# Performance work log

Measured on AMD Instinct MI355X. Metric: run time of the kernel, lower is better.

## Reference

```python
"""One inference step of a hybrid diffusion / flow-matching trunk (DEPTH layers, shared weights).

Layer pattern: even layers = one sub-layer with two parallel head groups sharing one combined input
projection and one output projection: (A) short gated depthwise width-3 centred convolution and (B)
multi-head latent attention (low-rank compressed KV + decoupled 2-D axial rotary key). Odd layers = one
sub-layer with (C) chunked spatial-gating MLP (gMLP, 128-position chunks, one 128x128 mixing matrix per
head group). Every branch is widened Mamba-block style with a SiLU gate path. Pre-RMSNorm + adaLN
(shift, scale, gate from SiLU(cond)), plain residual adds, final RMSNorm.

Context tokens are modulated by c_ctx and read only context tokens; latent tokens are modulated by c and
read, in the attention layers, all cached context keys plus all latent keys in one softmax.

Inputs:
  x_prompt  (BATCH, SEQ, D_MODEL)            context tokens of new requests
  x_sample  (DEC_BATCH, DEC_SEQ, D_MODEL)    noisy latent tokens (grid width GRID_W)
  cache_ckv (DEC_BATCH, N_MLA_LAYERS, PAST_LEN, KV_LORA)  normalised compressed context KV latents
  cache_kpe (DEC_BATCH, N_MLA_LAYERS, PAST_LEN, QK_ROPE)  context decoupled rotary keys (no position)
  c (DEC_BATCH, D_MODEL), c_ctx (D_MODEL,), weights.
Output tuple:
  (y_prompt  (BATCH, SEQ, D_MODEL),
   y_sample  (DEC_BATCH, DEC_SEQ, D_MODEL),
   new_ckv   (BATCH, N_MLA_LAYERS, SEQ, KV_LORA),
   new_kpe   (BATCH, N_MLA_LAYERS, SEQ, QK_ROPE))
"""
import jax, jax.numpy as jnp
from jax import lax

D_MODEL = 2048
BATCH = 16
SEQ = 256
DEPTH = 4
DEC_BATCH = 8
DEC_SEQ = 4096
PAST_LEN = 512

GRID_W = 64
N_MLA_LAYERS = (DEPTH + 1) // 2
N_SG_LAYERS = DEPTH // 2
EPS = 1e-6
CONV_WIDTH = 2048
MLA_HEADS = 16
QK_NOPE = 128
QK_ROPE = 64
V_HEAD = 128
Q_LORA = 512
KV_LORA = 512
ROPE_BASE = 10000.0
Q_BLOCK = 128
MLA_WIDTH = MLA_HEADS * V_HEAD
CHUNK = 128
SG_WIDTH = 4096
SG_GROUPS = 16
EVEN_IN = 4 * CONV_WIDTH + Q_LORA + KV_LORA + QK_ROPE + MLA_WIDTH
EVEN_SPLITS = (CONV_WIDTH, 2 * CONV_WIDTH, 3 * CONV_WIDTH, 4 * CONV_WIDTH,
               4 * CONV_WIDTH + Q_LORA, 4 * CONV_WIDTH + Q_LORA + KV_LORA,
               4 * CONV_WIDTH + Q_LORA + KV_LORA + QK_ROPE)
EVEN_MIX = CONV_WIDTH + MLA_WIDTH
ODD_IN = 3 * SG_WIDTH


F32 = jnp.float32


def rmsnorm(x, g):
    x32 = x.astype(F32)
    y = x32 * lax.rsqrt(jnp.mean(x32 * x32, axis=-1, keepdims=True) + EPS) * g.astype(F32)
    return y.astype(x.dtype)


def layernorm(x, g, b):
    x32 = x.astype(F32)
    mu = jnp.mean(x32, axis=-1, keepdims=True)
    xc = x32 - mu
    var = jnp.mean(xc * xc, axis=-1, keepdims=True)
    return (xc * lax.rsqrt(var + EPS) * g.astype(F32) + b.astype(F32)).astype(x.dtype)


def ada_mod(cond, w, b):
    m = jax.nn.silu(cond) @ w + b
    return jnp.split(m[:, None, :], 3, axis=-1)


def dwconv3(x, w):
    xp = jnp.pad(x, ((0, 0), (1, 1), (0, 0)))
    return xp[:, :-2] * w[0] + xp[:, 1:-1] * w[1] + xp[:, 2:] * w[2]


def axial_rope_tables(n):
    rows = n // GRID_W
    row = jnp.repeat(jnp.arange(rows, dtype=F32), GRID_W)
    col = jnp.tile(jnp.arange(GRID_W, dtype=F32), rows)
    n_freq = QK_ROPE // 4
    inv = ROPE_BASE ** (-jnp.arange(n_freq, dtype=F32) / n_freq)
    ar = row[:, None] * inv
    ac = col[:, None] * inv
    ang = jnp.concatenate([ar, ar, ac, ac], axis=-1)
    return jnp.cos(ang), jnp.sin(ang)


def apply_rope(x, cos, sin):
    xr = x.reshape(x.shape[:-1] + (2, 2, QK_ROPE // 4))
    rot = jnp.stack([-xr[..., 1, :], xr[..., 0, :]], axis=-2).reshape(x.shape)
    return (x.astype(F32) * cos + rot.astype(F32) * sin).astype(x.dtype)


def mla_attend(q_nope, q_pe, k_nope, k_pe, v):
    bsz, n, h, _ = q_nope.shape
    nb = n // Q_BLOCK
    qn = q_nope.reshape(bsz, nb, Q_BLOCK, h, QK_NOPE).transpose(1, 0, 2, 3, 4)
    qp = q_pe.reshape(bsz, nb, Q_BLOCK, h, QK_ROPE).transpose(1, 0, 2, 3, 4)
    scale = (QK_NOPE + QK_ROPE) ** -0.5

    def block(args):
        qn_b, qp_b = args
        s = (jnp.einsum('bqhd,bkhd->bhqk', qn_b, k_nope, preferred_element_type=F32)
             + jnp.einsum('bqhr,bkr->bhqk', qp_b, k_pe, preferred_element_type=F32))
        p = jax.nn.softmax(s * scale, axis=-1)
        return jnp.einsum('bhqk,bkhd->bqhd', p.astype(v.dtype), v)

    o = lax.map(block, (qn, qp))
    return o.transpose(1, 0, 2, 3, 4).reshape(bsz, n, h * V_HEAD)


def even_mixer(h, w_in, conv_w, q_norm_g, w_qb, kv_norm_g, w_kvb, w_out, rope, ctx):
    bsz, n, _ = h.shape
    cb, cc, cx, cg, q_a, ckv_raw, kpe, mg = jnp.split(h @ w_in, EVEN_SPLITS, axis=-1)
    y_conv = cb * dwconv3(cc * cx, conv_w) * jax.nn.silu(cg)
    q = (rmsnorm(q_a, q_norm_g) @ w_qb).reshape(bsz, n, MLA_HEADS, QK_NOPE + QK_ROPE)
    q_nope, q_pe = q[..., :QK_NOPE], q[..., QK_NOPE:]
    ckv = rmsnorm(ckv_raw, kv_norm_g)
    if rope is None:
        kpe_keys = kpe
    else:
        cos, sin = rope
        q_pe = apply_rope(q_pe, cos[:, None, :], sin[:, None, :])
        kpe_keys = apply_rope(kpe, cos, sin)
    if ctx is None:
        ckv_all, kpe_all = ckv, kpe_keys
    else:
        ckv_all = jnp.concatenate([ctx[0], ckv], axis=1)
        kpe_all = jnp.concatenate([ctx[1], kpe_keys], axis=1)
    kv = (ckv_all @ w_kvb).reshape(bsz, ckv_all.shape[1], MLA_HEADS, QK_NOPE + V_HEAD)
    k_nope, v = kv[..., :QK_NOPE], kv[..., QK_NOPE:]
    y_att = mla_attend(q_nope, q_pe, k_nope, kpe_all, v) * jax.nn.silu(mg)
    out = jnp.concatenate([y_conv, y_att], axis=-1) @ w_out
    return out, ckv, kpe


def odd_mixer(h, w_in, ln_g, ln_b, w_s, b_s, w_out):
    bsz, n, _ = h.shape
    u, v, g = jnp.split(h @ w_in, 3, axis=-1)
    v = layernorm(v, ln_g, ln_b)
    vc = v.reshape(bsz, n // CHUNK, CHUNK, SG_GROUPS, SG_WIDTH // SG_GROUPS)
    vs = jnp.einsum('gpq,bcqgd->bcpgd', w_s, vc) + b_s.T[:, :, None]
    y = u * vs.reshape(bsz, n, SG_WIDTH) * jax.nn.silu(g)
    return y @ w_out


def trunk(x, cond, rope, cache_ckv, cache_kpe, norm_g, w_ada, b_ada,
          e_w_in, e_conv_w, e_q_norm_g, e_w_qb, e_kv_norm_g, e_w_kvb, e_w_out,
          o_w_in, o_ln_g, o_ln_b, o_w_s, o_b_s, o_w_out, final_g):
    ckvs, kpes = [], []
    for l in range(DEPTH):
        shift, scale, gate = ada_mod(cond, w_ada[l], b_ada[l])
        h = rmsnorm(x, norm_g[l]) * (1 + scale) + shift
        i = l // 2
        if l % 2 == 0:
            ctx = None if cache_ckv is None else (cache_ckv[:, i], cache_kpe[:, i])
            out, ckv, kpe = even_mixer(h, e_w_in[i], e_conv_w[i], e_q_norm_g[i], e_w_qb[i],
                                       e_kv_norm_g[i], e_w_kvb[i], e_w_out[i], rope, ctx)
            ckvs.append(ckv)
            kpes.append(kpe)
        else:
            out = odd_mixer(h, o_w_in[i], o_ln_g[i], o_ln_b[i], o_w_s[i], o_b_s[i], o_w_out[i])
        x = x + gate * out
    return rmsnorm(x, final_g), ckvs, kpes


def setup_inputs(seed: int = 0) -> dict:
    key = jax.random.key(seed)
    ks = jax.random.split(key, 24)
    nrm = jax.random.normal
    D = D_MODEL
    return {
        'x_prompt': nrm(ks[0], (BATCH, SEQ, D), F32),
        'x_sample': nrm(ks[1], (DEC_BATCH, DEC_SEQ, D), F32),
        'cache_ckv': nrm(ks[2], (DEC_BATCH, N_MLA_LAYERS, PAST_LEN, KV_LORA), F32),
        'cache_kpe': nrm(ks[3], (DEC_BATCH, N_MLA_LAYERS, PAST_LEN, QK_ROPE), F32),
        'c': nrm(ks[4], (DEC_BATCH, D), F32),
        'c_ctx': nrm(ks[5], (D,), F32),
        'norm_g': 1.0 + 0.02 * nrm(ks[6], (DEPTH, D), F32),
        'w_ada': nrm(ks[7], (DEPTH, D, 3 * D), F32) * D ** -0.5,
        'b_ada': 0.02 * nrm(ks[8], (DEPTH, 3 * D), F32),
        'e_w_in': nrm(ks[9], (N_MLA_LAYERS, D, EVEN_IN), F32) * D ** -0.5,
        'e_conv_w': nrm(ks[10], (N_MLA_LAYERS, 3, CONV_WIDTH), F32) * 3 ** -0.5,
        'e_q_norm_g': 1.0 + 0.02 * nrm(ks[11], (N_MLA_LAYERS, Q_LORA), F32),
        'e_w_qb': nrm(ks[12], (N_MLA_LAYERS, Q_LORA, MLA_HEADS * (QK_NOPE + QK_ROPE)), F32) * Q_LORA ** -0.5,
        'e_kv_norm_g': 1.0 + 0.02 * nrm(ks[13], (N_MLA_LAYERS, KV_LORA), F32),
        'e_w_kvb': nrm(ks[14], (N_MLA_LAYERS, KV_LORA, MLA_HEADS * (QK_NOPE + V_HEAD)), F32) * KV_LORA ** -0.5,
        'e_w_out': nrm(ks[15], (N_MLA_LAYERS, EVEN_MIX, D), F32) * EVEN_MIX ** -0.5,
        'o_w_in': nrm(ks[16], (N_SG_LAYERS, D, ODD_IN), F32) * D ** -0.5,
        'o_ln_g': 1.0 + 0.02 * nrm(ks[17], (N_SG_LAYERS, SG_WIDTH), F32),
        'o_ln_b': 0.02 * nrm(ks[18], (N_SG_LAYERS, SG_WIDTH), F32),
        'o_w_s': nrm(ks[19], (N_SG_LAYERS, SG_GROUPS, CHUNK, CHUNK), F32) * CHUNK ** -0.5,
        'o_b_s': 1.0 + 0.1 * nrm(ks[20], (N_SG_LAYERS, SG_GROUPS, CHUNK), F32),
        'o_w_out': nrm(ks[21], (N_SG_LAYERS, SG_WIDTH, D), F32) * SG_WIDTH ** -0.5,
        'final_g': 1.0 + 0.02 * nrm(ks[22], (D,), F32),
    }


def reference(x_prompt, x_sample, cache_ckv, cache_kpe, c, c_ctx, norm_g, w_ada, b_ada,
              e_w_in, e_conv_w, e_q_norm_g, e_w_qb, e_kv_norm_g, e_w_kvb, e_w_out,
              o_w_in, o_ln_g, o_ln_b, o_w_s, o_b_s, o_w_out, final_g):
    y_prompt, ckvs, kpes = trunk(x_prompt, c_ctx[None, :], None, None, None, norm_g, w_ada, b_ada,
                                 e_w_in, e_conv_w, e_q_norm_g, e_w_qb, e_kv_norm_g, e_w_kvb, e_w_out,
                                 o_w_in, o_ln_g, o_ln_b, o_w_s, o_b_s, o_w_out, final_g)
    new_ckv = jnp.stack(ckvs, axis=1)
    new_kpe = jnp.stack(kpes, axis=1)
    rope = axial_rope_tables(x_sample.shape[1])
    y_sample, _, _ = trunk(x_sample, c, rope, cache_ckv, cache_kpe, norm_g, w_ada, b_ada,
                           e_w_in, e_conv_w, e_q_norm_g, e_w_qb, e_kv_norm_g, e_w_kvb, e_w_out,
                           o_w_in, o_ln_g, o_ln_b, o_w_s, o_b_s, o_w_out, final_g)
    return (y_prompt, y_sample, new_ckv, new_kpe)
```

## Files before the change

kernel.hip:

```cpp
#include <hip/hip_runtime.h>
#include <cstdio>
#include <cstdint>
namespace pg8 {
#define PG8_LAS __attribute__((address_space(3)))
typedef unsigned short bf16_t;
typedef short bf16x8 __attribute__((ext_vector_type(8)));
typedef float f32x4 __attribute__((ext_vector_type(4)));
typedef unsigned u32x4 __attribute__((ext_vector_type(4)));
constexpr int BM = 256, BK = 64, HALF = 128, HTB = HALF * BK * 2  , STAGE_BYTES = 8 * HTB, NXCD = 8, WGM = 8;

__host__ __device__ __forceinline__ int lds_byte(int r, int c) { const int st = (r >> 4) * 2 + (c >> 5), rr = r & 15, cc = c & 31, ob = rr * 64 + cc * 2; return st * 1024 + (ob ^ (((ob >> 9) & 1) << 5)); }
__host__ __device__ __forceinline__ void stage_rc(int b, int& R, int& C) { const int st = b / 1024, sb = b % 1024, swz = sb ^ (((sb >> 9) & 1) << 5); R = (st >> 1) * 16 + swz / 64; C = (st & 1) * 32 + (swz % 64) / 2; }
__host__ __device__ __forceinline__ int perm32(int rho) { const int n = rho >> 4, i = rho & 15; return 8 * (i >> 2) + 4 * n + (i & 3); }

struct Unit { int pm, pn; };
struct Gemm { const bf16_t* A; const bf16_t* Bt; int M, N, K; };

struct StaticOrder {
    int nM, nN, nwg, G, c; unsigned q8, r8, nig, mnig;
    __host__ __device__ void init(int M, int N, int G_, int c_) { nM = M / BM; nN = N / BM; nwg = nM * nN; G = G_; c = c_; q8 = (unsigned)nwg / NXCD; r8 = (unsigned)nwg % NXCD; nig = (unsigned)(WGM * nN);
        mnig = (unsigned)((0x100000000ull + nig - 1) / nig); }
    __host__ __device__ bool next(int i, Unit& u) const {
        const unsigned L = (unsigned)i * (unsigned)G + (unsigned)c; if (L >= (unsigned)nwg) return false;
        const unsigned xcd = L & 7u, off = L >> 3; const unsigned wgid = (xcd < r8 ? xcd * (q8 + 1u) : r8 * (q8 + 1u) + (xcd - r8) * q8) + off;
        const unsigned gid = (unsigned)(((unsigned long long)wgid * mnig) >> 32), rem = wgid - gid * nig;
        u.pm = (int)(gid * WGM + (rem & (WGM - 1))); u.pn = (int)(rem / WGM); return true;
    }
    __device__ __forceinline__ void a_ready(const Unit&) const {}
    __device__ __forceinline__ void done(const Unit&) const {}
};
__device__ __forceinline__ unsigned cvt_pk_bf16(float lo, float hi) { unsigned r; asm volatile("v_cvt_pk_bf16_f32 %0, %1, %2" : "=v"(r) : "v"(lo), "v"(hi)); return r; }
typedef float f32x2 __attribute__((ext_vector_type(2)));
template <class Epi, class Sched, bool ALIGN_EPI = false, bool SP2 = false>
__device__ __forceinline__ void gemm_phase(PG8_LAS unsigned char* lds, const Gemm g, const Sched& S, const Epi& E) {
    int tid_ = threadIdx.x; asm volatile("" : "+v"(tid_));
    const int tid = tid_, wid = __builtin_amdgcn_readfirstlane(tid >> 6), lane = tid & 63, wr = wid >> 2, wc = wid & 3, fr = lane & 15, fq = lane >> 4;
    const int K = g.K, nt = K / BK;
    unsigned voffA[2], voffB[2];
#pragma unroll
    for (int i = 0; i < 2; ++i) { int R, C; stage_rc(tid * 16 + i * 8192, R, C); const int Rb = Epi::PERM ? ((R & ~31) + perm32(R & 31)) : R;
        voffA[i] = (unsigned)(R * K + C) * 2u; voffB[i] = (unsigned)(Rb * K + C) * 2u; }
    const size_t kstep = (size_t)(BK * 2);
    const size_t hstep = (size_t)HALF * K * 2;
    const size_t tstep = 2 * hstep;
    const unsigned ldsw = (unsigned)wid * 1024u;
    const int aoff = lds_byte(wr * 64 + fr, fq * 8), boff = lds_byte(wc * 32 + fr, fq * 8);
#define PG8_SA(b, h) (((b) * 2 + (h)) * HTB)
#define PG8_SB(b, h) ((4 + (b) * 2 + (h)) * HTB)
#define PG8_STAGE(bufoff, gbase, voff) do { _Pragma("unroll") for (int _i = 0; _i < 2; ++_i) \
        __builtin_amdgcn_global_load_lds((const unsigned*)((const char*)(gbase) + (voff)[_i]), (PG8_LAS unsigned*)(lds + (bufoff) + ldsw + _i * 8192), 16, 0, 0); } while (0)
#define PG8_LDA(dst, b, h) do { _Pragma("unroll") for (int m = 0; m < 4; ++m) _Pragma("unroll") for (int k = 0; k < 2; ++k) dst[m][k] = *(const PG8_LAS bf16x8*)(lds + PG8_SA(b, h) + aoff + m * 2048 + k * 1024); } while (0)
#define PG8_LDB(dst, b, h) do { _Pragma("unroll") for (int n = 0; n < 2; ++n) _Pragma("unroll") for (int k = 0; k < 2; ++k) dst[n][k] = *(const PG8_LAS bf16x8*)(lds + PG8_SB(b, h) + boff + n * 2048 + k * 1024); } while (0)
#define PG8_MMA(ai, bj, At, Bt) do { __builtin_amdgcn_s_setprio(1); _Pragma("unroll") for (int m = 0; m < 4; ++m) _Pragma("unroll") for (int n = 0; n < 2; ++n) _Pragma("unroll") for (int k = 0; k < 2; ++k) \
        acc[ai][bj][m][n] = __builtin_amdgcn_mfma_f32_16x16x32_bf16(Bt[n][k], At[m][k], acc[ai][bj][m][n], 0, 0, 0); __builtin_amdgcn_s_setprio(0); } while (0)
#define PG8_WAIT_V(n) asm volatile("s_waitcnt vmcnt(" #n ")" ::: "memory")
#define PG8_WAIT_L(n) asm volatile("s_waitcnt lgkmcnt(" #n ")" ::: "memory")
#define PG8_BAR __builtin_amdgcn_s_barrier()
#define PG8_SCHED __builtin_amdgcn_sched_barrier(0)
    Unit cur, nxt; int ui = 0;
    if (!S.next(0, cur)) return;
    f32x4 acc[2][2][4][2];
#pragma unroll
    for (int a = 0; a < 2; ++a)
#pragma unroll
        for (int b = 0; b < 2; ++b)
#pragma unroll
            for (int m = 0; m < 4; ++m)
#pragma unroll
                for (int n = 0; n < 2; ++n) acc[a][b][m][n] = (f32x4){0.f, 0.f, 0.f, 0.f};
    bf16x8 At[4][2], B0[2][2], B1[2][2];
    const char* cA = (const char*)g.A + (size_t)cur.pm * tstep; const char* cB = (const char*)g.Bt + (size_t)cur.pn * tstep;
    S.a_ready(cur);
    if constexpr (SP2) {
        PG8_STAGE(PG8_SB(0, 0), cB, voffB); PG8_STAGE(PG8_SB(0, 1), cB + hstep, voffB); PG8_STAGE(PG8_SA(0, 0), cA, voffA); PG8_STAGE(PG8_SA(0, 1), cA + hstep, voffA);
        if (wr == 1) PG8_BAR;
        PG8_WAIT_V(2); PG8_BAR;
        PG8_STAGE(PG8_SB(1, 0), cB + kstep, voffB); PG8_STAGE(PG8_SA(1, 0), cA + kstep, voffA); PG8_STAGE(PG8_SB(1, 1), cB + hstep + kstep, voffB);
        PG8_WAIT_V(6); PG8_BAR;
    } else {
        PG8_STAGE(PG8_SB(0, 0), cB, voffB); PG8_STAGE(PG8_SA(0, 0), cA, voffA); PG8_STAGE(PG8_SB(0, 1), cB + hstep, voffB); PG8_STAGE(PG8_SA(0, 1), cA + hstep, voffA);
        if (wr == 1) PG8_BAR;
        PG8_WAIT_V(4); PG8_BAR;
        PG8_STAGE(PG8_SB(1, 0), cB + kstep, voffB); PG8_STAGE(PG8_SA(1, 0), cA + kstep, voffA); PG8_STAGE(PG8_SB(1, 1), cB + hstep + kstep, voffB);
        PG8_WAIT_V(6); PG8_BAR;
    }
    for (;;) {
        const bool has_next = S.next(ui + 1, nxt);
        const char* nA = has_next ? (const char*)g.A + (size_t)nxt.pm * tstep : cA; const char* nB = has_next ? (const char*)g.Bt + (size_t)nxt.pn * tstep : cB;
        for (int t = 0; t < nt; t += 2) {
            const bool last = (t == nt - 2);
            const char* a1 = cA + (size_t)(t + 1) * kstep;
            const char* a2 = last ? nA : cA + (size_t)(t + 2) * kstep; const char* b2 = last ? nB : cB + (size_t)(t + 2) * kstep;
            const char* a3 = a2 + kstep; const char* b3 = b2 + kstep;
            if (last && has_next) S.a_ready(nxt);
            if constexpr (SP2) {
            PG8_LDB(B0, 0, 0); PG8_LDB(B1, 0, 1); PG8_SCHED; PG8_LDA(At, 0, 0); PG8_STAGE(PG8_SA(1, 1), a1 + hstep, voffA);
            PG8_WAIT_V(8); PG8_WAIT_L(0); PG8_BAR; PG8_MMA(0, 0, At, B0); PG8_MMA(0, 1, At, B1); PG8_BAR; PG8_SCHED;
            PG8_LDA(At, 0, 1); PG8_STAGE(PG8_SB(0, 0), b2, voffB); PG8_STAGE(PG8_SB(0, 1), b2 + hstep, voffB); PG8_STAGE(PG8_SA(0, 0), a2, voffA);
            PG8_WAIT_V(8); PG8_WAIT_L(0); PG8_BAR; PG8_MMA(1, 0, At, B0); PG8_MMA(1, 1, At, B1); PG8_BAR; PG8_SCHED;
            PG8_LDB(B0, 1, 0); PG8_LDB(B1, 1, 1); PG8_SCHED; PG8_LDA(At, 1, 0); PG8_STAGE(PG8_SA(0, 1), a2 + hstep, voffA);
            PG8_WAIT_V(8); PG8_WAIT_L(0); PG8_BAR; PG8_MMA(0, 0, At, B0); PG8_MMA(0, 1, At, B1); PG8_BAR; PG8_SCHED;
            PG8_LDA(At, 1, 1); PG8_STAGE(PG8_SB(1, 0), b3, voffB); PG8_STAGE(PG8_SB(1, 1), b3 + hstep, voffB); PG8_STAGE(PG8_SA(1, 0), a3, voffA);
            PG8_WAIT_V(8); PG8_WAIT_L(0); PG8_BAR; PG8_MMA(1, 0, At, B0); PG8_MMA(1, 1, At, B1); PG8_BAR; PG8_SCHED;
            } else {
            PG8_LDB(B0, 0, 0); PG8_SCHED; PG8_LDA(At, 0, 0); PG8_STAGE(PG8_SA(1, 1), a1 + hstep, voffA);
            PG8_WAIT_L(8); PG8_BAR; PG8_WAIT_L(0); PG8_MMA(0, 0, At, B0); PG8_BAR; PG8_SCHED;
            PG8_LDB(B1, 0, 1); PG8_STAGE(PG8_SB(0, 0), b2, voffB);
            PG8_BAR; PG8_WAIT_L(0); PG8_MMA(0, 1, At, B1); PG8_BAR;
            PG8_LDA(At, 0, 1); PG8_STAGE(PG8_SA(0, 0), a2, voffA);
            PG8_BAR; PG8_WAIT_L(0); PG8_MMA(1, 0, At, B0); PG8_BAR; PG8_SCHED;
            PG8_STAGE(PG8_SB(0, 1), b2 + hstep, voffB);
            PG8_WAIT_V(6); PG8_BAR; PG8_MMA(1, 1, At, B1); PG8_BAR;
            PG8_LDB(B0, 1, 0); PG8_SCHED; PG8_LDA(At, 1, 0); PG8_STAGE(PG8_SA(0, 1), a2 + hstep, voffA);
            PG8_WAIT_L(8); PG8_BAR; PG8_WAIT_L(0); PG8_MMA(0, 0, At, B0); PG8_BAR; PG8_SCHED;
            PG8_LDB(B1, 1, 1); PG8_STAGE(PG8_SB(1, 0), b3, voffB);
            PG8_BAR; PG8_WAIT_L(0); PG8_MMA(0, 1, At, B1); PG8_BAR;
            PG8_LDA(At, 1, 1); PG8_STAGE(PG8_SA(1, 0), a3, voffA);
            PG8_BAR; PG8_WAIT_L(0); PG8_MMA(1, 0, At, B0); PG8_BAR; PG8_SCHED;
            PG8_STAGE(PG8_SB(1, 1), b3 + hstep, voffB);
            PG8_WAIT_V(6); PG8_BAR; PG8_MMA(1, 1, At, B1); PG8_BAR;
            }
        }
        if constexpr (ALIGN_EPI) { if (wr == 0) PG8_BAR; }
        if constexpr (!Epi::AFTER_DRAIN) { E(acc, cur, wr, wc, fr, fq); S.done(cur); }
        if (!has_next) break;
#pragma unroll
        for (int a = 0; a < 2; ++a)
#pragma unroll
            for (int b = 0; b < 2; ++b)
#pragma unroll
                for (int m = 0; m < 4; ++m)
#pragma unroll
                    for (int n = 0; n < 2; ++n) acc[a][b][m][n] = (f32x4){0.f, 0.f, 0.f, 0.f};
        cur = nxt; cA = nA; cB = nB; ++ui;
        if constexpr (ALIGN_EPI) { if (wr == 1) PG8_BAR; }
    }
    PG8_WAIT_V(0);
    if constexpr (!ALIGN_EPI) { if (wr == 0) PG8_BAR; }
    PG8_BAR;
    if constexpr (Epi::AFTER_DRAIN) { E.fused(acc, cur, wr, wc, fr, fq, lds, wid, lane); S.done(cur); }
#undef PG8_SA
#undef PG8_SB
#undef PG8_STAGE
#undef PG8_LDA
#undef PG8_LDB
#undef PG8_MMA
#undef PG8_WAIT_V
#undef PG8_WAIT_L
#undef PG8_BAR
#undef PG8_SCHED
}
}

#define GAS __attribute__((address_space(1)))
#define LAS __attribute__((address_space(3)))
typedef unsigned short bf16;
typedef unsigned v4u __attribute__((ext_vector_type(4)));
typedef unsigned v2u __attribute__((ext_vector_type(2)));
typedef float f32x2 __attribute__((ext_vector_type(2)));
typedef float f32x4 __attribute__((ext_vector_type(4)));
typedef float f32x16 __attribute__((ext_vector_type(16)));
typedef short bf16x8 __attribute__((ext_vector_type(8)));
typedef short s16x4 __attribute__((ext_vector_type(4)));
typedef GAS unsigned gu32;
#define RLX_AGENT __ATOMIC_RELAXED, __HIP_MEMORY_SCOPE_AGENT
#define LDS_WAIT() asm volatile("s_waitcnt lgkmcnt(0)" ::: "memory")
#define VM_WAIT() asm volatile("s_waitcnt vmcnt(0)" ::: "memory")
#define SBAR() __builtin_amdgcn_sched_barrier(0)
using pg8::cvt_pk_bf16;
__device__ __forceinline__ float bflo(unsigned w) { return __uint_as_float(w << 16); }
__device__ __forceinline__ float bfhi(unsigned w) { return __uint_as_float(w & 0xffff0000u); }
__device__ __forceinline__ float silu_f(float x) { return x * __builtin_amdgcn_rcpf(1.0f + __builtin_amdgcn_exp2f(-1.4426950408889634f * x)); }
__device__ __forceinline__ f32x4 silu4(f32x4 v) { f32x4 r; r.x = silu_f(v.x); r.y = silu_f(v.y); r.z = silu_f(v.z); r.w = silu_f(v.w); return r; }
__device__ __forceinline__ v2u pack4(f32x4 v) { v2u r; r.x = cvt_pk_bf16(v.x, v.y); r.y = cvt_pk_bf16(v.z, v.w); return r; }
__device__ __forceinline__ v4u pack8(f32x4 a, f32x4 b) { v4u r; r.x = cvt_pk_bf16(a.x, a.y); r.y = cvt_pk_bf16(a.z, a.w); r.z = cvt_pk_bf16(b.x, b.y); r.w = cvt_pk_bf16(b.z, b.w); return r; }
__device__ __forceinline__ f32x4 unp_lo(v4u q) { return (f32x4){bflo(q.x), bfhi(q.x), bflo(q.y), bfhi(q.y)}; }
__device__ __forceinline__ f32x4 unp_hi(v4u q) { return (f32x4){bflo(q.z), bfhi(q.z), bflo(q.w), bfhi(q.w)}; }
__device__ __forceinline__ v4u zero4() { v4u z = {0u, 0u, 0u, 0u}; asm volatile("" : "+v"(z)); return z; }
template <int M> __device__ __forceinline__ float xor_lt32(float v) { return __builtin_bit_cast(float, __builtin_amdgcn_ds_swizzle(__builtin_bit_cast(int, v), (M << 10) | 0x1f)); }
__device__ __forceinline__ float sum_halves(float v) { const unsigned u = __builtin_bit_cast(unsigned, v); const auto r = __builtin_amdgcn_permlane32_swap(u, u, false, false);
    return __builtin_bit_cast(float, (unsigned)r[0]) + __builtin_bit_cast(float, (unsigned)r[1]); }
__device__ __forceinline__ float wave_sum(float v) {
    v += xor_lt32<1>(v); v += xor_lt32<2>(v); v += xor_lt32<4>(v); v += xor_lt32<8>(v); v += xor_lt32<16>(v);
    return sum_halves(v);
}

constexpr int DM = 2048, NPR = 4096, NSM = 32768, MT = 36864, KVR = 40960, KVS = 4608;
constexpr float EPS = 1e-6f;
constexpr int EVEN_IN = 11328, EVEN_NV = 11520, ODD_IN = 12288;
constexpr size_t MiB = 1u << 20;
constexpr size_t WS_CTL = 0, CTL_ZERO_BYTES = 65536;
constexpr size_t WS_MOD = 1 * MiB;
constexpr size_t WS_ROPE = 2 * MiB - 65536;
constexpr size_t WS_W = 2 * MiB;
constexpr size_t WE_IN = WS_W, WE_QB = WS_W + 45 * MiB, WE_KVB = WS_W + 48 * MiB, WE_OUT = WS_W + 52 * MiB;

constexpr size_t WS_CKV = 70 * MiB;
constexpr size_t WS_KPE = 110 * MiB;
constexpr size_t A0 = 116 * MiB;
constexpr size_t WS_MIX = A0, WS_QN = A0 + 288 * MiB, WS_HE = A0 + 324 * MiB, WS_PPB = A0 + 468 * MiB, WS_U1B = A0 + 504 * MiB, WS_QA = A0 + 592 * MiB, WS_CKVR = A0 + 628 * MiB;
constexpr size_t WS_Q = A0 + 324 * MiB, WS_KV = A0 + 432 * MiB;
constexpr size_t WS_HO = 2 * MiB, WS_STATS = 146 * MiB, WS_VR = 164 * MiB, WS_UG = 452 * MiB;
constexpr size_t WS_XB = 815 * MiB;
constexpr size_t WS_WO = 959 * MiB;
constexpr size_t WO_IN = WS_WO, WO_OUT = WS_WO + 48 * MiB, WO_S = WS_WO + 64 * MiB;
constexpr size_t WS_END = WS_WO + 65 * MiB;
static_assert(WS_CKVR + 36 * MiB <= WS_XB && WS_UG + 288 * MiB <= WS_XB && WS_XB + 144 * MiB <= WS_WO && WS_END == 1024 * MiB, "map");
static_assert(WS_MOD + 4 * 9 * 6144 * 4 <= WS_ROPE && WS_ROPE + 8192 <= WS_W, "map");
static_assert(WS_Q + (size_t)MT * 1536 * 2 <= WS_KV && WS_KV + (size_t)KVR * 2048 * 2 <= WS_QA, "map");
static_assert(WS_STATS + (size_t)MT * 64 * 8 <= WS_VR && WS_HO + 144 * MiB <= WS_STATS, "map");
constexpr int CW_TMO = 0, CW_BAR = 4096;
constexpr int RING_BYTES = 131072, LDSCTL_OFF = RING_BYTES, MISC_OFF = LDSCTL_OFF + 320, LDS_BYTES = 147456;

namespace att {
constexpr int KN_OFF = 0, KP_OFF = 16384, V_OFF = 24576, SLOT = 40960, SCR_OFF = 2 * SLOT, ATT_LDS = SCR_OFF + 8 * 256;
constexpr float SCALE = 0.07216878364870322f;
constexpr float THR = 8.f;
__device__ __forceinline__ int crow(int r, int hi) { return (r & 3) + 8 * (r >> 2) + 4 * hi; }
__device__ __forceinline__ unsigned cvtpk(float lo, float hi) { unsigned r; asm volatile("v_cvt_pk_bf16_f32 %0, %1, %2" : "=v"(r) : "v"(lo), "v"(hi)); return r; }
__device__ __forceinline__ void partialSM(f32x16& p0, f32x16& p1, float& m_reg, float& mn, float& alpha) {
  constexpr float C = SCALE * 1.4426950408889634f;
  float pmax = p0[0];
#pragma unroll
  for (int r = 1; r < 16; ++r) pmax = fmaxf(pmax, p0[r]);
#pragma unroll
  for (int r = 0; r < 16; ++r) pmax = fmaxf(pmax, p1[r]);
  { auto rr = __builtin_amdgcn_permlane32_swap(__float_as_uint(pmax), __float_as_uint(pmax), false, false);
    pmax = fmaxf(__uint_as_float(rr[0]), __uint_as_float(rr[1])); }
  if (__builtin_expect(__all(pmax - m_reg <= THR / SCALE), 1)) { mn = m_reg; alpha = 1.f; }
  else { mn = fmaxf(m_reg, pmax); alpha = __builtin_amdgcn_exp2f((m_reg - mn) * C); m_reg = mn; }
  float mnC = -mn * C;
#pragma unroll
  for (int r = 0; r < 16; ++r) p0[r] = fmaf(p0[r], C, mnC);
#pragma unroll
  for (int r = 0; r < 16; ++r) p1[r] = fmaf(p1[r], C, mnC);
#pragma unroll
  for (int r = 0; r < 16; ++r) p0[r] = __builtin_amdgcn_exp2f(p0[r]);
}
__device__ __forceinline__ void finishSM(f32x16& p0, f32x16& p1, float alpha, float& l_reg, bf16x8& pa0, bf16x8& pa1, bf16x8& pa2, bf16x8& pa3) {
#pragma unroll
  for (int r = 0; r < 16; ++r) p1[r] = __builtin_amdgcn_exp2f(p1[r]);
  float ps = 0;
#pragma unroll
  for (int r = 0; r < 16; ++r) ps += p0[r];
#pragma unroll
  for (int r = 0; r < 16; ++r) ps += p1[r];
  { auto rr = __builtin_amdgcn_permlane32_swap(__float_as_uint(ps), __float_as_uint(ps), false, false);
    ps = __uint_as_float(rr[0]) + __uint_as_float(rr[1]); }
  l_reg = l_reg * alpha + ps;
#define PK4(P, BASE, OUT) do { unsigned a0 = cvtpk(P[BASE + 0], P[BASE + 1]), a1 = cvtpk(P[BASE + 2], P[BASE + 3]);   \
    unsigned b0 = cvtpk(P[BASE + 4], P[BASE + 5]), b1 = cvtpk(P[BASE + 6], P[BASE + 7]);                              \
    auto r0 = __builtin_amdgcn_permlane32_swap(a0, b0, false, false); auto r1 = __builtin_amdgcn_permlane32_swap(a1, b1, false, false); \
    v4u w = {r0[0], r1[0], r0[1], r1[1]}; OUT = __builtin_bit_cast(bf16x8, w); } while (0)
  PK4(p0, 0, pa0); PK4(p0, 8, pa1); PK4(p1, 0, pa2); PK4(p1, 8, pa3);
#undef PK4
}
#ifndef QK_PF
#define QK_PF 3
#endif
#define ATT_ALL_QF 1
template <int OFF> __device__ __forceinline__ bf16x8 lds_rd128(int addr) { bf16x8 r; asm volatile("ds_read_b128 %0, %1 offset:%2" : "=v"(r) : "v"(addr), "i"(OFF)); return r; }
template <int N> __device__ __forceinline__ void lgkm_wait() { asm volatile("s_waitcnt lgkmcnt(%0)" :: "i"(N) : "memory"); __builtin_amdgcn_sched_barrier(0); }
template <int S> __device__ __forceinline__ void qkt(f32x16& p0, f32x16& p1, int kbn, int kbp, const bf16x8* qr) {
  p0 = f32x16{}; p1 = f32x16{};
  bf16x8 f0[12], f1[12];
#define LDK(d) do { if ((d) < 8) { const int a_ = kbn ^ ((d) << 5); f0[d] = lds_rd128<S * SLOT + KN_OFF>(a_); f1[d] = lds_rd128<S * SLOT + KN_OFF + 8192>(a_); } \
                    else { const int a_ = kbp ^ (((d) - 8) << 5); f0[d] = lds_rd128<S * SLOT + KP_OFF>(a_); f1[d] = lds_rd128<S * SLOT + KP_OFF + 4096>(a_); } } while (0)
#define QSTEP(d0) do { if ((d0) + QK_PF < 12) LDK((d0) + QK_PF); lgkm_wait<2 * ((d0) + QK_PF < 12 ? QK_PF : 11 - (d0))>(); \
    p0 = __builtin_amdgcn_mfma_f32_32x32x16_bf16(f0[d0], qr[d0], p0, 0, 0, 0); p1 = __builtin_amdgcn_mfma_f32_32x32x16_bf16(f1[d0], qr[d0], p1, 0, 0, 0); } while (0)
#pragma unroll
  for (int d = 0; d < QK_PF; ++d) LDK(d);
  QSTEP(0); QSTEP(1); QSTEP(2); QSTEP(3); QSTEP(4); QSTEP(5); QSTEP(6); QSTEP(7); QSTEP(8); QSTEP(9); QSTEP(10); QSTEP(11);
#undef QSTEP
#undef LDK
}
__device__ __forceinline__ int v_st(int k, int c) { const int kk = (k & ~0xC) | ((k & 4) << 1) | ((k & 8) >> 1); return ((kk >> 3) * 4 + (c >> 5)) * 512 + ((kk & 7) * 32 + (c & 31)) * 2; }
__device__ __forceinline__ int v_rd_base(int lane) { return ((lane & 3) << 3) | (((lane >> 2) & 3) << 6) | (((lane >> 4) & 1) << 5) | (((lane >> 5) & 1) << 8); }
constexpr int v_rd_off(int d0, int ks, int half) { return d0 * 512 + ks * 4096 + half * 2048; }
template <int OFF> __device__ __forceinline__ s16x4 tr_read(int vb) {
  s16x4 r; asm volatile("ds_read_b64_tr_b16 %0, %1 offset:%2" : "=&v"(r) : "v"(vb), "i"(OFF) : "memory"); return r;
}
struct VGrp { s16x4 l0, h0, l1, h1, l2, h2, l3, h3; };
template <int D0> __device__ __forceinline__ void v_load(VGrp& g, int vb) {
  g.l0 = tr_read<v_rd_off(D0, 0, 0)>(vb); g.h0 = tr_read<v_rd_off(D0, 0, 1)>(vb); g.l1 = tr_read<v_rd_off(D0, 1, 0)>(vb); g.h1 = tr_read<v_rd_off(D0, 1, 1)>(vb);
  g.l2 = tr_read<v_rd_off(D0, 2, 0)>(vb); g.h2 = tr_read<v_rd_off(D0, 2, 1)>(vb); g.l3 = tr_read<v_rd_off(D0, 3, 0)>(vb); g.h3 = tr_read<v_rd_off(D0, 3, 1)>(vb);
}
struct StepDma { const unsigned char* kn; const unsigned char* kp; const unsigned char* vp; LAS unsigned char* lk; LAS unsigned char* lv; unsigned okn, okp, ov; bool doK; };
#define ATT_GLDS_(gp, lp) __builtin_amdgcn_global_load_lds((const unsigned*)(gp), (LAS unsigned*)(lp), 16, 0, 0)
#define ATT_GLDS_AT(base, off, lp) do { unsigned o_ = (off); asm volatile("" : "+v"(o_)); __builtin_amdgcn_global_load_lds((const unsigned*)((base) + o_), (LAS unsigned*)(lp), 16, 0, 0); } while (0)
template <int S> __device__ __forceinline__ void qkt_fin(f32x16& n0, f32x16& n1, int kbn, int kbp, const bf16x8* qr,
                                                       f32x16& p0, f32x16& p1, float alpha, float& l_reg, bf16x8& pa0, bf16x8& pa1, bf16x8& pa2, bf16x8& pa3, const StepDma& dm, int vb, VGrp& va) {
  n0 = f32x16{}; n1 = f32x16{};
  bf16x8 f0[12], f1[12]; float s0, s1, s2, s3;
#define LDK(d) do { if ((d) < 8) { const int a_ = kbn ^ ((d) << 5); f0[d] = lds_rd128<S * SLOT + KN_OFF>(a_); f1[d] = lds_rd128<S * SLOT + KN_OFF + 8192>(a_); } \
                    else { const int a_ = kbp ^ (((d) - 8) << 5); f0[d] = lds_rd128<S * SLOT + KP_OFF>(a_); f1[d] = lds_rd128<S * SLOT + KP_OFF + 4096>(a_); } } while (0)
#define QSTEP(d0) do { if ((d0) + QK_PF < 12) LDK((d0) + QK_PF); lgkm_wait<2 * ((d0) + QK_PF < 12 ? QK_PF : 11 - (d0))>(); \
    n0 = __builtin_amdgcn_mfma_f32_32x32x16_bf16(f0[d0], qr[d0], n0, 0, 0, 0); n1 = __builtin_amdgcn_mfma_f32_32x32x16_bf16(f1[d0], qr[d0], n1, 0, 0, 0); } while (0)
#define QSTEPV(d0) do { lgkm_wait<2 * (11 - (d0)) + 8>();   \
    n0 = __builtin_amdgcn_mfma_f32_32x32x16_bf16(f0[d0], qr[d0], n0, 0, 0, 0); n1 = __builtin_amdgcn_mfma_f32_32x32x16_bf16(f1[d0], qr[d0], n1, 0, 0, 0); } while (0)
#define EXP4(b) do { p1[b] = __builtin_amdgcn_exp2f(p1[b]); p1[b + 1] = __builtin_amdgcn_exp2f(p1[b + 1]); p1[b + 2] = __builtin_amdgcn_exp2f(p1[b + 2]); p1[b + 3] = __builtin_amdgcn_exp2f(p1[b + 3]); } while (0)
#define SUM8(P, b) (((P[b] + P[b + 1]) + (P[b + 2] + P[b + 3])) + ((P[b + 4] + P[b + 5]) + (P[b + 6] + P[b + 7])))
#define PK4(P, BASE, OUT) do { unsigned a0 = cvtpk(P[BASE + 0], P[BASE + 1]), a1 = cvtpk(P[BASE + 2], P[BASE + 3]);   \
    unsigned b0 = cvtpk(P[BASE + 4], P[BASE + 5]), b1 = cvtpk(P[BASE + 6], P[BASE + 7]);                              \
    auto r0 = __builtin_amdgcn_permlane32_swap(a0, b0, false, false); auto r1 = __builtin_amdgcn_permlane32_swap(a1, b1, false, false); \
    v4u w = {r0[0], r1[0], r0[1], r1[1]}; OUT = __builtin_bit_cast(bf16x8, w); } while (0)
#pragma unroll
  for (int d = 0; d < QK_PF; ++d) LDK(d);
  QSTEP(0); s0 = SUM8(p0, 0); if (dm.doK) ATT_GLDS_AT(dm.kn, dm.okn, dm.lk + KN_OFF);
  QSTEP(1); s1 = SUM8(p0, 8); if (dm.doK) ATT_GLDS_AT(dm.kn + 32 * 4096, dm.okn, dm.lk + KN_OFF + 8192);
  QSTEP(2); PK4(p0, 0, pa0);  if (dm.doK) ATT_GLDS_AT(dm.kp, dm.okp, dm.lk + KP_OFF);
  QSTEP(3); PK4(p0, 8, pa1);  ATT_GLDS_AT(dm.vp, dm.ov, dm.lv);
  QSTEP(4); EXP4(0);          ATT_GLDS_AT(dm.vp + 32 * 4096, dm.ov, dm.lv + 8192);
  QSTEP(5); EXP4(4);
  QSTEP(6); EXP4(8);
  QSTEP(7); EXP4(12);
  QSTEP(8); s2 = SUM8(p1, 0);
  QSTEP(9); s3 = SUM8(p1, 8);
  { float ps = (s0 + s1) + (s2 + s3); auto rr = __builtin_amdgcn_permlane32_swap(__float_as_uint(ps), __float_as_uint(ps), false, false);
    ps = __uint_as_float(rr[0]) + __uint_as_float(rr[1]); l_reg = l_reg * alpha + ps; }
  v_load<0>(va, vb);
  QSTEPV(10); PK4(p1, 0, pa2);
  QSTEPV(11); PK4(p1, 8, pa3);
#undef QSTEPV
#undef PK4
#undef SUM8
#undef EXP4
#undef QSTEP
#undef LDK
}
template <int N> __device__ __forceinline__ void v_wait() { asm volatile("s_waitcnt lgkmcnt(%0)" :: "i"(N) : "memory"); SBAR(); }
__device__ __forceinline__ void v_mma(f32x16& od, const VGrp& g, bf16x8 pa0, bf16x8 pa1, bf16x8 pa2, bf16x8 pa3) {
#define PK(L, H) (bf16x8){L[0], L[1], L[2], L[3], H[0], H[1], H[2], H[3]}
  od = __builtin_amdgcn_mfma_f32_32x32x16_bf16(pa0, PK(g.l0, g.h0), od, 0, 0, 0);
  od = __builtin_amdgcn_mfma_f32_32x32x16_bf16(pa1, PK(g.l1, g.h1), od, 0, 0, 0);
  od = __builtin_amdgcn_mfma_f32_32x32x16_bf16(pa2, PK(g.l2, g.h2), od, 0, 0, 0);
  od = __builtin_amdgcn_mfma_f32_32x32x16_bf16(pa3, PK(g.l3, g.h3), od, 0, 0, 0);
#undef PK
}
__device__ __forceinline__ void pv_d0(f32x16* o, int vb, bf16x8 pa0, bf16x8 pa1, bf16x8 pa2, bf16x8 pa3) {
  VGrp a, b;
  v_load<0>(a, vb); v_load<1>(b, vb);
  v_wait<8>(); v_mma(o[0], a, pa0, pa1, pa2, pa3); SBAR();
  v_load<2>(a, vb);
  v_wait<8>(); v_mma(o[1], b, pa0, pa1, pa2, pa3); SBAR();
  v_load<3>(b, vb);
  v_wait<8>(); v_mma(o[2], a, pa0, pa1, pa2, pa3); SBAR();
  v_wait<0>(); v_mma(o[3], b, pa0, pa1, pa2, pa3);
}
__device__ __forceinline__ void pv_part(f32x16* o, int vb, VGrp& a  , bf16x8 pa0, bf16x8 pa1, bf16x8 pa2, bf16x8 pa3, f32x16& p0, f32x16& p1, float& m_reg, float& alpha) {
  constexpr float C = SCALE * 1.4426950408889634f;
  VGrp b;
  v_load<1>(b, vb);
  v_wait<8>(); v_mma(o[0], a, pa0, pa1, pa2, pa3);
  float pmax = fmaxf(p0[0], p0[1]);
#pragma unroll
  for (int r = 2; r < 16; ++r) pmax = fmaxf(pmax, p0[r]);
#pragma unroll
  for (int r = 0; r < 16; ++r) pmax = fmaxf(pmax, p1[r]);
  asm volatile("" : "+v"(pmax)); SBAR();
  v_load<2>(a, vb);
  v_wait<8>(); v_mma(o[1], b, pa0, pa1, pa2, pa3);
  { auto rr = __builtin_amdgcn_permlane32_swap(__float_as_uint(pmax), __float_as_uint(pmax), false, false); pmax = fmaxf(__uint_as_float(rr[0]), __uint_as_float(rr[1])); }
  const bool keep = __all(pmax - m_reg <= THR / SCALE);
  const float mn = keep ? m_reg : fmaxf(m_reg, pmax);
  alpha = __builtin_amdgcn_exp2f((m_reg - mn) * C); m_reg = mn;
  const float mnC = -mn * C;
#pragma unroll
  for (int r = 0; r < 16; ++r) p0[r] = fmaf(p0[r], C, mnC);
  asm volatile("" : "+v"(p0)); SBAR();
  v_load<3>(b, vb);
  v_wait<8>(); v_mma(o[2], a, pa0, pa1, pa2, pa3);
#pragma unroll
  for (int r = 0; r < 16; ++r) p1[r] = fmaf(p1[r], C, mnC);
#pragma unroll
  for (int r = 0; r < 6; ++r) p0[r] = __builtin_amdgcn_exp2f(p0[r]);
  asm volatile("" : "+v"(p0), "+v"(p1)); SBAR();
  v_wait<0>(); v_mma(o[3], b, pa0, pa1, pa2, pa3);
#pragma unroll
  for (int r = 6; r < 16; ++r) p0[r] = __builtin_amdgcn_exp2f(p0[r]);
  asm volatile("" : "+v"(p0));
}
#define ATT_GLDS(gp, lp) __builtin_amdgcn_global_load_lds((const unsigned*)(gp), (LAS unsigned*)(lp), 16, 0, 0)
#define ATT_BAR() do { asm volatile("" ::: "memory"); __builtin_amdgcn_s_barrier(); asm volatile("" ::: "memory"); } while (0)
__device__ __forceinline__ void unit(LAS unsigned char* lds, const bf16* __restrict__ Qb, int ldq, const unsigned char* __restrict__ Kn, const unsigned char* __restrict__ Vp, const unsigned char* __restrict__ Kp,
                                     int NT, bf16* Ob, int ldo, const bf16* Gb, int ldg) {
  int tid_ = threadIdx.x; asm volatile("" : "+v"(tid_));
  const int tid = tid_, wid = __builtin_amdgcn_readfirstlane(tid >> 6), lane = tid & 63, r32 = lane & 31, hi = lane >> 5;
  LAS float* scr = (LAS float*)(lds + SCR_OFF) + wid * 64; LAS float* li_l = scr; LAS float* al_l = scr + 32;
  float m_reg = -1e30f, l_reg = 0.f; f32x16 o[4] = {}; bf16x8 qr[12];
  { const bf16* Qw = Qb + (size_t)(wid * 32 + r32) * ldq + hi * 8;
#pragma unroll
    for (int d0 = 0; d0 < 12; ++d0) qr[d0] = *(const bf16x8*)(Qw + d0 * 16); }
  const unsigned offKn = (unsigned)((4 * wid + (lane >> 4)) * 4096 + (((lane & 15) ^ ((4 * wid + (lane >> 4)) & 15)) << 4));
  const unsigned offKp = (unsigned)((8 * wid + (lane >> 3)) * 128 + (((lane & 7) ^ (((8 * wid + (lane >> 3)) >> 1) & 7)) << 4));
  unsigned offV; { const int kk = 8 * (wid >> 1) + ((lane & 31) >> 2); const int k = (kk & ~0xC) | ((kk & 4) << 1) | ((kk & 8) >> 1); const int c = (2 * (wid & 1) + (lane >> 5)) * 32 + 8 * (lane & 3); offV = (unsigned)(k * 4096 + c * 2); }
  const int vb0 = (int)(unsigned)(uintptr_t)(lds + V_OFF) + v_rd_base(lane);
  const int kbn = (int)(unsigned)(uintptr_t)lds + r32 * 256 + ((hi ^ (r32 & 1)) << 4) + (((r32 & 15) >> 1) << 5);
  const int kbp = (int)(unsigned)(uintptr_t)lds + r32 * 128 + ((hi ^ ((r32 >> 1) & 1)) << 4) + ((((r32 >> 1) & 7) >> 1) << 5);
#define ISSUE_K(j, s) do { const unsigned char* g_ = Kn + (size_t)(j) * (64 * 4096) + offKn; LAS unsigned char* l_ = lds + (s) * SLOT + KN_OFF + wid * 1024; \
    ATT_GLDS(g_, l_); ATT_GLDS(g_ + 32 * 4096, l_ + 8192); ATT_GLDS(Kp + (size_t)(j) * (64 * 128) + offKp, lds + (s) * SLOT + KP_OFF + wid * 1024); } while (0)
#define ISSUE_V(j, s) do { const unsigned char* g_ = Vp + (size_t)(j) * (64 * 4096) + offV; LAS unsigned char* l_ = lds + (s) * SLOT + V_OFF + wid * 1024; \
    ATT_GLDS(g_, l_); ATT_GLDS(g_ + 32 * 4096, l_ + 8192); } while (0)
#define RESC(a) do { if (__any((a) < 1.f)) { if (hi == 0) al_l[r32] = (a); asm volatile("s_waitcnt lgkmcnt(0)" ::: "memory"); \
    _Pragma("unroll") for (int d = 0; d < 4; ++d) _Pragma("unroll") for (int r = 0; r < 16; ++r) o[d][r] *= al_l[crow(r, hi)]; } } while (0)
#define STEP_END() do { asm volatile("s_waitcnt vmcnt(0)" ::: "memory"); ATT_BAR(); } while (0)
  f32x16 pA0, pA1, pB0, pB1; float mnA, mnB, alA, alB; bf16x8 pa0, pa1, pa2, pa3;
#define STEP_QF(N0, N1, mnN, alN, P0, P1, alP, kslot, vbase, DM) do { VGrp va_; SBAR(); qkt_fin<kslot>(N0, N1, kbn, kbp, qr, P0, P1, alP, l_reg, pa0, pa1, pa2, pa3, DM, vbase, va_); SBAR(); \
    pv_part(o, vbase, va_, pa0, pa1, pa2, pa3, N0, N1, m_reg, alN); SBAR(); RESC(alN); } while (0)
#define MK_DMA(jk, sk, jv, sv, dok) StepDma{Kn + (size_t)(jk) * (64 * 4096), Kp + (size_t)(jk) * (64 * 128), Vp + (size_t)(jv) * (64 * 4096), \
    lds + (sk) * SLOT + wid * 1024, lds + (sv) * SLOT + V_OFF + wid * 1024, offKn, offKp, offV, (dok)}
#define MAINLOOP_QF() do { \
  ISSUE_K(0, 0); STEP_END(); \
  ISSUE_K(1, 1); ISSUE_V(0, 0); \
  qkt<0>(pA0, pA1, kbn, kbp, qr); partialSM(pA0, pA1, m_reg, mnA, alA); \
  STEP_END(); \
  for (int j = 1; j + 1 < NT; j += 2) { \
    { const StepDma dm_ = MK_DMA(j + 1, 0, j, 1, true); STEP_QF(pB0, pB1, mnB, alB, pA0, pA1, alA, 1, vb0, dm_); } STEP_END(); \
    { const StepDma dm_ = MK_DMA(j + 2, 1, j + 1, 0, j + 2 < NT); STEP_QF(pA0, pA1, mnA, alA, pB0, pB1, alB, 0, vb0 + SLOT, dm_); } STEP_END(); \
  } \
  { const StepDma dm_ = MK_DMA(NT - 1, 0, NT - 1, 1, false); STEP_QF(pB0, pB1, mnB, alB, pA0, pA1, alA, 1, vb0, dm_); } STEP_END(); \
  finishSM(pB0, pB1, alB, l_reg, pa0, pa1, pa2, pa3); SBAR(); \
  pv_d0(o, vb0 + SLOT, pa0, pa1, pa2, pa3); } while (0)
#define STEP_FQ(N0, N1, mnN, alN, P0, P1, alP, kslot, vbase) do { finishSM(P0, P1, alP, l_reg, pa0, pa1, pa2, pa3); SBAR(); pv_d0(o, vbase, pa0, pa1, pa2, pa3); SBAR(); \
    qkt<kslot>(N0, N1, kbn, kbp, qr); partialSM(N0, N1, m_reg, mnN, alN); RESC(alN); } while (0)
#define MAINLOOP(STEP) do { \
  ISSUE_K(0, 0); STEP_END(); \
  ISSUE_K(1, 1); ISSUE_V(0, 0); \
  qkt<0>(pA0, pA1, kbn, kbp, qr); partialSM(pA0, pA1, m_reg, mnA, alA); \
  STEP_END(); \
  for (int j = 1; j + 1 < NT; j += 2) { \
    ISSUE_K(j + 1, 0); ISSUE_V(j, 1); \
    STEP(pB0, pB1, mnB, alB, pA0, pA1, alA, 1, vb0); STEP_END(); \
    if (j + 2 < NT) ISSUE_K(j + 2, 1); \
    ISSUE_V(j + 1, 0); \
    STEP(pA0, pA1, mnA, alA, pB0, pB1, alB, 0, vb0 + SLOT); STEP_END(); \
  } \
  ISSUE_V(NT - 1, 1); \
  STEP(pB0, pB1, mnB, alB, pA0, pA1, alA, 1, vb0); STEP_END(); \
  finishSM(pB0, pB1, alB, l_reg, pa0, pa1, pa2, pa3); SBAR(); \
  pv_d0(o, vb0 + SLOT, pa0, pa1, pa2, pa3); } while (0)
#if defined(ATT_ALL_QF)
  MAINLOOP_QF();
#elif defined(ATT_ALL_FQ)
  MAINLOOP(STEP_FQ);
#else
  MAINLOOP(STEP_FQ);
#endif
#undef MAINLOOP
#undef MAINLOOP_QF
#undef MK_DMA
#undef STEP_QF
#undef STEP_FQ
  if (hi == 0) li_l[r32] = l_reg; asm volatile("s_waitcnt lgkmcnt(0)" ::: "memory");
  float rli[16];
#pragma unroll
  for (int r = 0; r < 16; ++r) rli[r] = __builtin_amdgcn_rcpf(li_l[crow(r, hi)]);
  ATT_BAR();
  { LAS unsigned char* stg = lds + wid * 8192;
#pragma unroll
    for (int r = 0; r < 16; ++r) {
#pragma unroll
      for (int d0 = 0; d0 < 4; ++d0) *(LAS bf16*)(stg + crow(r, hi) * 256 + (d0 * 32 + r32) * 2) = (bf16)(cvtpk(o[d0][r] * rli[r], 0.f) & 0xffffu); }
    asm volatile("s_waitcnt lgkmcnt(0)" ::: "memory");
#pragma unroll
    for (int j = 0; j < 8; ++j) { const int id = lane + 64 * j, row = id >> 4, cg = id & 15, orow = wid * 32 + row;
      const v4u a = *(const LAS v4u*)(stg + row * 256 + cg * 16), g = *(const v4u*)(Gb + (size_t)orow * ldg + cg * 8);
      v4u w; w.x = cvtpk(bflo(a.x) * bflo(g.x), bfhi(a.x) * bfhi(g.x)); w.y = cvtpk(bflo(a.y) * bflo(g.y), bfhi(a.y) * bfhi(g.y));
      w.z = cvtpk(bflo(a.z) * bflo(g.z), bfhi(a.z) * bfhi(g.z)); w.w = cvtpk(bflo(a.w) * bflo(g.w), bfhi(a.w) * bfhi(g.w));
      *(v4u*)(Ob + (size_t)orow * ldo + cg * 8) = w; } }
  ATT_BAR();
#undef ISSUE_K
#undef ISSUE_V
#undef RESC
#undef STEP_END
}
}

namespace pg8 {
__device__ __forceinline__ float dpp_shr1(float v) { return __builtin_bit_cast(float, __builtin_amdgcn_update_dpp(0, __builtin_bit_cast(int, v), 0x111, 0xf, 0xf, true)); }
__device__ __forceinline__ float dpp_shl1(float v) { return __builtin_bit_cast(float, __builtin_amdgcn_update_dpp(0, __builtin_bit_cast(int, v), 0x101, 0xf, 0xf, true)); }
__device__ __forceinline__ int kvrow_of(int row) { return row < NPR ? row : NPR + ((row - NPR) >> 12) * KVS + 512 + ((row - NPR) & 4095); }
struct EpiEvenIn {
    static constexpr bool PERM = false, AFTER_DRAIN = false;
    bf16 *MIX, *PPB, *U1B, *QA, *CKVR, *KPE; float* nkpe; const float* rope; const float* cw;
    __device__ __forceinline__ void operator()(const f32x4 (&acc)[2][2][4][2], const Unit& u, int wr, int wc, int fr, int fq) const {
        const int row0 = u.pm * BM + wr * 64 + fr, pn = u.pn;
        if (pn < 32) {
            const int ch = 64 * pn + 16 * wc + 4 * fq;
            const f32x4 w0 = *(const f32x4*)(cw + ch), w1 = *(const f32x4*)(cw + 2048 + ch), w2 = *(const f32x4*)(cw + 4096 + ch);
            const bool edge = fr == 0 || fr == 15, nearb = edge || fr == 1 || fr == 14; const int slot = fr < 2 ? fr : fr - 12;
#pragma unroll
            for (int ai = 0; ai < 2; ++ai)
#pragma unroll
                for (int m = 0; m < 4; ++m) { const int row = row0 + ai * HALF + m * 16;
                    const f32x4 cb = acc[ai][0][m][0], cc = acc[ai][0][m][1], cx = acc[ai][1][m][0], cg = acc[ai][1][m][1];
                    const f32x4 p = cc * cx, u1 = cb * silu4(cg);
                    const f32x4 pm = {dpp_shr1(p.x), dpp_shr1(p.y), dpp_shr1(p.z), dpp_shr1(p.w)};
                    const f32x4 pp = {dpp_shl1(p.x), dpp_shl1(p.y), dpp_shl1(p.z), dpp_shl1(p.w)};
                    if (!edge) *(v2u*)(MIX + (size_t)row * 4096 + ch) = pack4(u1 * (w0 * pm + w1 * p + w2 * pp));
                    if (nearb) *(v2u*)(PPB + ((size_t)(row >> 4) * 4 + slot) * 2048 + ch) = pack4(p);
                    if (edge) *(v2u*)(U1B + ((size_t)(row >> 4) * 2 + (fr == 15 ? 1 : 0)) * 2048 + ch) = pack4(u1); }
        } else if (pn < 36) {
            bf16* dst = pn < 34 ? QA : CKVR; const int col = (pn & 1) * 256 + 32 * wc + 8 * fq;
#pragma unroll
            for (int ai = 0; ai < 2; ++ai)
#pragma unroll
                for (int m = 0; m < 4; ++m) { bf16* rp = dst + (size_t)(row0 + ai * HALF + m * 16) * 512 + col;
#pragma unroll
                    for (int bj = 0; bj < 2; ++bj) *(v4u*)(rp + bj * HALF) = pack8(acc[ai][bj][m][0], acc[ai][bj][m][1]); }
        } else if (pn == 36) {
            if (wc < 2) {
#pragma unroll
                for (int ai = 0; ai < 2; ++ai)
#pragma unroll
                    for (int m = 0; m < 4; ++m) { const int row = row0 + ai * HALF + m * 16; f32x4 x0 = acc[ai][0][m][0], x1 = acc[ai][0][m][1];
                        if (row < NPR) { float* op = nkpe + (size_t)(row >> 8) * (2 * 256 * 64) + (row & 255) * 64 + 32 * wc + 4 * fq; *(f32x4*)op = x0; *(f32x4*)(op + 16) = x1; }
                        else { const int nt = (row - NPR) & 4095, pos = wc == 0 ? (nt >> 6) : (nt & 63); const float* cs = rope + (pos * 16 + 4 * fq) * 2;
                            const f32x4 t0 = *(const f32x4*)cs, t1 = *(const f32x4*)(cs + 4); const f32x4 c = {t0.x, t0.z, t1.x, t1.z}, s = {t0.y, t0.w, t1.y, t1.w};
                            const f32x4 y0 = x0 * c - x1 * s, y1 = x1 * c + x0 * s; x0 = y0; x1 = y1; }
                        bf16* kp = KPE + (size_t)kvrow_of(row) * 64 + 32 * wc + 4 * fq; *(v2u*)kp = pack4(x0); *(v2u*)(kp + 16) = pack4(x1); }
            }
        } else {
            const int col = 2048 + (pn - 37) * 256 + 32 * wc + 8 * fq;
#pragma unroll
            for (int ai = 0; ai < 2; ++ai)
#pragma unroll
                for (int m = 0; m < 4; ++m) { bf16* rp = MIX + (size_t)(row0 + ai * HALF + m * 16) * 4096 + col;
#pragma unroll
                    for (int bj = 0; bj < 2; ++bj) *(v4u*)(rp + bj * HALF) = pack8(silu4(acc[ai][bj][m][0]), silu4(acc[ai][bj][m][1])); }
        }
    }
};
struct EpiStore {
    static constexpr bool PERM = false, AFTER_DRAIN = false;
    bf16* O; int ldc;
    __device__ __forceinline__ void operator()(const f32x4 (&acc)[2][2][4][2], const Unit& u, int wr, int wc, int fr, int fq) const {
        const int row0 = u.pm * BM + wr * 64 + fr, col = u.pn * BM + 32 * wc + 8 * fq;
#pragma unroll
        for (int ai = 0; ai < 2; ++ai)
#pragma unroll
            for (int m = 0; m < 4; ++m) { bf16* rp = O + (size_t)(row0 + ai * HALF + m * 16) * ldc + col;
#pragma unroll
                for (int bj = 0; bj < 2; ++bj) *(v4u*)(rp + bj * HALF) = pack8(acc[ai][bj][m][0], acc[ai][bj][m][1]); }
    }
};
struct EpiQ {
    static constexpr bool PERM = false, AFTER_DRAIN = false;
    bf16* Q; const float* rope;
    __device__ __forceinline__ void operator()(const f32x4 (&acc)[2][2][4][2], const Unit& u, int wr, int wc, int fr, int fq) const {
        const int row0 = u.pm * BM + wr * 64 + fr;
#pragma unroll
        for (int bj = 0; bj < 2; ++bj) { const int gi = 8 * u.pn + 4 * bj + wc, hl = gi / 6, sub = gi - 6 * hl;
            if (sub < 4) {
#pragma unroll
                for (int ai = 0; ai < 2; ++ai)
#pragma unroll
                    for (int m = 0; m < 4; ++m) *(v4u*)(Q + (size_t)(row0 + ai * HALF + m * 16) * 1536 + hl * 192 + 32 * sub + 8 * fq) = pack8(acc[ai][bj][m][0], acc[ai][bj][m][1]);
            } else { const int h = sub - 4;
#pragma unroll
                for (int ai = 0; ai < 2; ++ai)
#pragma unroll
                    for (int m = 0; m < 4; ++m) { const int row = row0 + ai * HALF + m * 16; f32x4 x0 = acc[ai][bj][m][0], x1 = acc[ai][bj][m][1];
                        if (row >= NPR) { const int nt = (row - NPR) & 4095, pos = h == 0 ? (nt >> 6) : (nt & 63); const float* cs = rope + (pos * 16 + 4 * fq) * 2;
                            const f32x4 t0 = *(const f32x4*)cs, t1 = *(const f32x4*)(cs + 4); const f32x4 c = {t0.x, t0.z, t1.x, t1.z}, s = {t0.y, t0.w, t1.y, t1.w};
                            const f32x4 y0 = x0 * c - x1 * s, y1 = x1 * c + x0 * s; x0 = y0; x1 = y1; }
                        bf16* qp = Q + (size_t)row * 1536 + hl * 192 + 128 + 32 * h + 4 * fq; *(v2u*)qp = pack4(x0); *(v2u*)(qp + 16) = pack4(x1); }
            }
        }
    }
};
struct EpiResid {
    static constexpr bool PERM = false, AFTER_DRAIN = false;
    const float* xp; const float* xs; bf16* xb; float* xo; const float* gate; int first, last;
    __device__ __forceinline__ void operator()(const f32x4 (&acc)[2][2][4][2], const Unit& u, int wr, int wc, int fr, int fq) const {
        const int row0 = u.pm * BM + wr * 64 + fr, col0 = u.pn * BM + wc * 32 + 8 * fq;
        const int cr = u.pm < 16 ? 0 : 1 + ((u.pm - 16) >> 4);
        const float* xin = u.pm < 16 ? xp : xs - (size_t)NPR * DM;
        const float* gp = gate + (size_t)cr * 6144 + col0;
        f32x4 gv[2][2];
#pragma unroll
        for (int bj = 0; bj < 2; ++bj)
#pragma unroll
            for (int n = 0; n < 2; ++n) gv[bj][n] = *(const f32x4*)(gp + bj * HALF + n * 4);
#pragma unroll
        for (int ai = 0; ai < 2; ++ai)
#pragma unroll
            for (int m = 0; m < 4; ++m) { const size_t off = (size_t)(row0 + ai * HALF + m * 16) * DM + col0;
#pragma unroll
                for (int bj = 0; bj < 2; ++bj) { f32x4 a, b;
                    if (first) { a = *(const f32x4*)(xin + off + bj * HALF); b = *(const f32x4*)(xin + off + bj * HALF + 4); }
                    else { const v4u w = *(const v4u*)(xb + off + bj * HALF); a = (f32x4){bflo(w.x), bfhi(w.x), bflo(w.y), bfhi(w.y)}; b = (f32x4){bflo(w.z), bfhi(w.z), bflo(w.w), bfhi(w.w)}; }
                    a += gv[bj][0] * acc[ai][bj][m][0]; b += gv[bj][1] * acc[ai][bj][m][1];
                    if (last) { *(f32x4*)(xo + off + bj * HALF) = a; *(f32x4*)(xo + off + bj * HALF + 4) = b; }
                    else *(v4u*)(xb + off + bj * HALF) = pack8(a, b); }
                asm volatile("" ::: "memory"); }
    }
};
struct EpiOddIn {
    static constexpr bool PERM = false, AFTER_DRAIN = false;
    bf16 *UG, *VR; float* stats;
    __device__ __forceinline__ void operator()(const f32x4 (&acc)[2][2][4][2], const Unit& u, int wr, int wc, int fr, int fq) const {
        const int row0 = u.pm * BM + wr * 64 + fr, pn = u.pn;
        if (pn < 32) {
            const int col = 128 * pn + 32 * wc + 8 * fq;
#pragma unroll
            for (int ai = 0; ai < 2; ++ai)
#pragma unroll
                for (int m = 0; m < 4; ++m) *(v4u*)(UG + (size_t)(row0 + ai * HALF + m * 16) * 4096 + col) = pack8(acc[ai][0][m][0] * silu4(acc[ai][1][m][0]), acc[ai][0][m][1] * silu4(acc[ai][1][m][1]));
        } else {
            const int col = (pn - 32) * 256 + 32 * wc + 8 * fq;
#pragma unroll
            for (int ai = 0; ai < 2; ++ai)
#pragma unroll
                for (int m = 0; m < 4; ++m) { const int row = row0 + ai * HALF + m * 16; bf16* rp = VR + (size_t)row * 4096 + col; float s = 0.f, q = 0.f;
#pragma unroll
                    for (int bj = 0; bj < 2; ++bj) { const f32x4 a = acc[ai][bj][m][0], b = acc[ai][bj][m][1]; *(v4u*)(rp + bj * HALF) = pack8(a, b);
                        s += (a.x + a.y) + (a.z + a.w) + (b.x + b.y) + (b.z + b.w); q += (a.x * a.x + a.y * a.y) + (a.z * a.z + a.w * a.w) + (b.x * b.x + b.y * b.y) + (b.z * b.z + b.w * b.w); }
                    s += xor_lt32<16>(s); s = sum_halves(s); q += xor_lt32<16>(q); q = sum_halves(q);
                    if (fq == 0) *(f32x2*)(stats + ((size_t)row * 64 + (pn - 32) * 4 + wc) * 2) = (f32x2){s, q}; }
        }
    }
};
}

#define XB_TMO      128
#define XB_XCNT(j)  (256  + 64 * (j))
#define XB_XSUB(j)  (1280 + 64 * (j))
#define XB_XGEN(j)  (2304 + 64 * (j))
#define XB_TOP      3328
#define XB_TOPGEN   3392
#define XCD_BAR_WORDS 3456
#define XB_SPIN_CAP (1u << 18)

__device__ __forceinline__ unsigned xb_ld(unsigned* p)              { return __hip_atomic_load(p, __ATOMIC_RELAXED, __HIP_MEMORY_SCOPE_AGENT); }
__device__ __forceinline__ unsigned xb_add(unsigned* p, unsigned v) { return __hip_atomic_fetch_add(p, v, __ATOMIC_RELAXED, __HIP_MEMORY_SCOPE_AGENT); }
__device__ __forceinline__ unsigned xb_xcc_id() { return (unsigned)__builtin_amdgcn_s_getreg((3 << 11) | 20) & 0xFu; }
#define XB_SPIN(cond, bar) do { unsigned _sp = 0; while (cond) { __builtin_amdgcn_s_sleep(1); \
    if ((++_sp & 255u) == 0u) { if (xb_ld(&(bar)[XB_TMO])) break; if (_sp > XB_SPIN_CAP) { atomicAdd(&(bar)[XB_TMO], 1u); break; } } } } while (0)

struct XcdBarrier {
    unsigned* bar; unsigned x;
    volatile LAS unsigned* st;
};

__device__ __forceinline__ XcdBarrier xcd_barrier_post(unsigned* bar, volatile LAS unsigned* st) {
    XcdBarrier b; b.bar = bar; b.x = xb_xcc_id(); b.st = st;
    if (threadIdx.x == 0) (void)xb_add(&bar[XB_XCNT(b.x)], 1u);
    return b;
}
__device__ __forceinline__ void xcd_barrier_complete(unsigned* bar, unsigned x, unsigned& nloc, unsigned& nx) {
    const unsigned G = gridDim.x * gridDim.y * gridDim.z;
    unsigned sum, cnt, mine, sp = 0u;
    for (;;) {
        sum = 0u; cnt = 0u; mine = 0u;
#pragma unroll
        for (unsigned j = 0; j < 16; ++j) { const unsigned c = xb_ld(&bar[XB_XCNT(j)]); sum += c; cnt += (c > 0u) ? 1u : 0u; mine = (j == x) ? c : mine; }
        if (sum == G) break;
        __builtin_amdgcn_s_sleep(1);
        if ((++sp & 255u) == 0u) { if (xb_ld(&bar[XB_TMO])) break; if (sp > XB_SPIN_CAP) { atomicAdd(&bar[XB_TMO], 1u); break; } }
    }
    nloc = mine > 0u ? mine : 1u; nx = cnt > 0u ? cnt : 1u;
}

__device__ __forceinline__ void xcd_barrier(const XcdBarrier& b) {
    asm volatile("s_waitcnt vmcnt(0)" ::: "memory");
    __syncthreads();
    if (threadIdx.x == 0) {
        unsigned* bar = b.bar;
        __builtin_amdgcn_s_waitcnt(0);
        unsigned nloc = b.st[0], nx = b.st[1];
        if (nloc == 0u) { xcd_barrier_complete(bar, b.x, nloc, nx); b.st[0] = nloc; b.st[1] = nx; }
        const unsigned old = xb_add(&bar[XB_XSUB(b.x)], 1u);
        const unsigned gen = old / nloc;
        if (old + 1u == (gen + 1u) * nloc) {
            __builtin_amdgcn_fence(__ATOMIC_RELEASE, "agent");
            asm volatile("s_waitcnt vmcnt(0)" ::: "memory");
            const unsigned og = xb_add(&bar[XB_TOP], 1u);
            const unsigned tg = og / nx;
            if (og + 1u == (tg + 1u) * nx) xb_add(&bar[XB_TOPGEN], 1u);
            else XB_SPIN(xb_ld(&bar[XB_TOPGEN]) == tg, bar);
            __builtin_amdgcn_fence(__ATOMIC_ACQUIRE, "agent");
            xb_add(&bar[XB_XGEN(b.x)], 1u);
            asm volatile("s_waitcnt vmcnt(0)" ::: "memory");
        } else {
            XB_SPIN(xb_ld(&bar[XB_XGEN(b.x)]) == gen, bar);
            __builtin_amdgcn_fence(__ATOMIC_ACQUIRE, "agent");
            asm volatile("s_waitcnt vmcnt(0)" ::: "memory");
        }
    }
    __syncthreads();
}

__device__ __forceinline__ int inv32(int j) { return 16 * ((j >> 2) & 1) + 4 * (j >> 3) + (j & 3); }
struct DestEvenIn { __device__ __forceinline__ int operator()(int n) const {
    if (n < 8192) { const int seg = n >> 11, ch = n & 2047, t = ch >> 6, ci = ch & 63; return 256 * t + 128 * (seg >> 1) + 32 * (ci >> 4) + 16 * (seg & 1) + (ci & 15); }
    if (n < 9216) return (n & ~31) + inv32(n & 31);
    if (n < 9280) return n;
    const int m = n - 9280; return 9472 + (m & ~31) + inv32(m & 31); } };
struct DestQb { __device__ __forceinline__ int operator()(int n) const { const int h = n / 192, j = n - 192 * h; return j < 128 ? 192 * h + (j & ~31) + inv32(j & 31) : n; } };
struct DestP32 { __device__ __forceinline__ int operator()(int n) const { return (n & ~31) + inv32(n & 31); } };
struct DestId { __device__ __forceinline__ int operator()(int n) const { return n; } };
struct DestOddIn { __device__ __forceinline__ int operator()(int n) const {
    if (n < 4096) return 256 * (n >> 7) + ((n & 127) & ~31) + inv32(n & 31);
    if (n < 8192) { const int ch = n - 4096; return 8192 + (ch & ~31) + inv32(ch & 31); }
    const int ch = n - 8192; return 256 * (ch >> 7) + 128 + ((ch & 127) & ~31) + inv32(ch & 31); } };
template <class DestFn> __device__ __forceinline__ void cvt_item(const float* __restrict__ W, int K, int N, bf16* __restrict__ WT, const DestFn& dest, const float* __restrict__ kscale, LAS float* scr, int item, int lane) {
    const int nblk = N / 32, kb = item / nblk, nb = item - kb * nblk, k0 = 64 * kb, n0 = 32 * nb;
    f32x4 v[8];
#pragma unroll
    for (int i = 0; i < 8; ++i) v[i] = *(const f32x4*)(W + (size_t)(k0 + 8 * i + (lane >> 3)) * N + n0 + 4 * (lane & 7));
#pragma unroll
    for (int i = 0; i < 8; ++i) { const int kk = 8 * i + (lane >> 3); f32x4 x = v[i]; if (kscale) x = x * kscale[k0 + kk]; LAS float* p = scr + kk * 33 + 4 * (lane & 7); p[0] = x.x; p[1] = x.y; p[2] = x.z; p[3] = x.w; }
    LDS_WAIT(); asm volatile("" ::: "memory");
    const int c = lane & 7;
#pragma unroll
    for (int j = 0; j < 4; ++j) { const int n = (lane >> 3) + 8 * j; const LAS float* s = scr + (8 * c) * 33 + n;
        v4u o; o.x = cvt_pk_bf16(s[0 * 33], s[1 * 33]); o.y = cvt_pk_bf16(s[2 * 33], s[3 * 33]); o.z = cvt_pk_bf16(s[4 * 33], s[5 * 33]); o.w = cvt_pk_bf16(s[6 * 33], s[7 * 33]);
        *(v4u*)(WT + (size_t)dest(n0 + n) * K + k0 + 8 * c) = o; }
    LDS_WAIT(); asm volatile("" ::: "memory");
}
__device__ __forceinline__ void modnorm_rows(const float* __restrict__ xp, const float* __restrict__ xs, const float* __restrict__ xo, int first, const float* __restrict__ g, const float* __restrict__ mod  ,
                                             bf16* __restrict__ H, int gw, int ngw, int lane) {
    for (int rb = gw; rb < MT; rb += 2 * ngw) {
        f32x4 v[2][8];
#pragma unroll
        for (int t = 0; t < 2; ++t) { const int row = rb + t * ngw < MT ? rb + t * ngw : rb;
            const float* xr = first ? (row < NPR ? xp + (size_t)row * DM : xs + (size_t)(row - NPR) * DM) : xo + (size_t)row * DM;
#pragma unroll
            for (int j = 0; j < 8; ++j) v[t][j] = *(const f32x4*)(xr + 4 * lane + 256 * j); }
#pragma unroll
        for (int t = 0; t < 2; ++t) { const int row = rb + t * ngw; if (row >= MT) break;
            const int cr = row < NPR ? 0 : 1 + ((row - NPR) >> 12);
            const float* md = mod + (size_t)cr * 6144; float ss = 0.f;
#pragma unroll
            for (int j = 0; j < 8; ++j) ss += (v[t][j].x * v[t][j].x + v[t][j].y * v[t][j].y) + (v[t][j].z * v[t][j].z + v[t][j].w * v[t][j].w);
            const float rstd = __builtin_amdgcn_rsqf(wave_sum(ss) * (1.f / DM) + EPS);
#pragma unroll
            for (int j = 0; j < 8; ++j) { const int c = 4 * lane + 256 * j; const f32x4 gg = *(const f32x4*)(g + c), sh = *(const f32x4*)(md + c), sc = *(const f32x4*)(md + 2048 + c);
                *(v2u*)(H + (size_t)row * DM + c) = pack4(v[t][j] * rstd * gg * (sc + 1.f) + sh); } }
    }
}
__device__ __forceinline__ void modnorm_rows_bf(const bf16* __restrict__ xb, const float* __restrict__ g, const float* __restrict__ mod  , bf16* __restrict__ H, int gw, int ngw, int lane) {
    for (int rb = gw; rb < MT; rb += 2 * ngw) {
        v4u v[2][4];
#pragma unroll
        for (int t = 0; t < 2; ++t) { const int row = rb + t * ngw < MT ? rb + t * ngw : rb;
#pragma unroll
            for (int j = 0; j < 4; ++j) v[t][j] = *(const v4u*)(xb + (size_t)row * DM + 8 * lane + 512 * j); }
#pragma unroll
        for (int t = 0; t < 2; ++t) { const int row = rb + t * ngw; if (row >= MT) break;
            const int cr = row < NPR ? 0 : 1 + ((row - NPR) >> 12);
            const float* md = mod + (size_t)cr * 6144; float ss = 0.f; f32x4 xa[4], xc[4];
#pragma unroll
            for (int j = 0; j < 4; ++j) { xa[j] = unp_lo(v[t][j]); xc[j] = unp_hi(v[t][j]);
                ss += (xa[j].x * xa[j].x + xa[j].y * xa[j].y) + (xa[j].z * xa[j].z + xa[j].w * xa[j].w) + (xc[j].x * xc[j].x + xc[j].y * xc[j].y) + (xc[j].z * xc[j].z + xc[j].w * xc[j].w); }
            const float rstd = __builtin_amdgcn_rsqf(wave_sum(ss) * (1.f / DM) + EPS);
#pragma unroll
            for (int j = 0; j < 4; ++j) { const int c = 8 * lane + 512 * j;
                const f32x4 g0 = *(const f32x4*)(g + c), g1 = *(const f32x4*)(g + c + 4), s0 = *(const f32x4*)(md + c), s1 = *(const f32x4*)(md + c + 4), c0 = *(const f32x4*)(md + 2048 + c), c1 = *(const f32x4*)(md + 2048 + c + 4);
                *(v4u*)(H + (size_t)row * DM + c) = pack8(xa[j] * rstd * g0 * (c0 + 1.f) + s0, xc[j] * rstd * g1 * (c1 + 1.f) + s1); } }
    }
}
__device__ __forceinline__ void adaln_item(LAS unsigned char* lds, const float* __restrict__ c, const float* __restrict__ c_ctx, const float* __restrict__ w_ada, const float* __restrict__ b_ada, float* __restrict__ MOD, int item, int tid) {
    LAS float* sc = (LAS float*)lds;
#pragma unroll 6
    for (int i = tid; i < 9 * 2048; i += 512) { const int r = i >> 11, k = i & 2047; sc[i] = silu_f(r == 0 ? c_ctx[k] : c[(r - 1) * 2048 + k]); }
    __syncthreads();
    const int l = item / 24, cb = item - 24 * l, lane = tid & 63, w = tid >> 6;
    const float* W = w_ada + ((size_t)l * 2048 + w * 256) * 6144 + cb * 256 + lane * 4;
    f32x4 acc[9];
#pragma unroll
    for (int r = 0; r < 9; ++r) acc[r] = (f32x4){0.f, 0.f, 0.f, 0.f};
#pragma unroll 4
    for (int k = 0; k < 256; k += 4) {
        const f32x4 w0 = *(const f32x4*)(W + (size_t)(k + 0) * 6144), w1 = *(const f32x4*)(W + (size_t)(k + 1) * 6144), w2 = *(const f32x4*)(W + (size_t)(k + 2) * 6144), w3 = *(const f32x4*)(W + (size_t)(k + 3) * 6144);
#pragma unroll
        for (int r = 0; r < 9; ++r) { const f32x4 s = *(const LAS f32x4*)(sc + r * 2048 + w * 256 + k); acc[r] += w0 * s.x + w1 * s.y + w2 * s.z + w3 * s.w; }
    }
    __syncthreads();
    LAS float* red = (LAS float*)lds;
#pragma unroll
    for (int r = 0; r < 9; ++r) *(LAS f32x4*)(red + (w * 9 + r) * 256 + lane * 4) = acc[r];
    __syncthreads();
    for (int o = tid; o < 9 * 256; o += 512) { const int r = o >> 8, cc = o & 255; float s = b_ada[l * 6144 + cb * 256 + cc];
#pragma unroll
        for (int w2 = 0; w2 < 8; ++w2) s += red[(w2 * 9 + r) * 256 + cc];
        MOD[(size_t)(l * 9 + r) * 6144 + cb * 256 + cc] = s; }
    __syncthreads();
}
__device__ const double ROPE_CT[16] = {0.5403023058681398, 0.8460091102817079, 0.9504152802551828, 0.9842302344700946, 0.9950041652780258, 0.9984192777926645, 0.9995000416652778, 0.9998418902836144,
                                       0.9999500004166653, 0.9999841886533658, 0.9999950000041666, 0.9999984188615866, 0.9999995000000417, 0.9999998418861211, 0.9999999500000004, 0.9999999841886117};
__device__ const double ROPE_ST[16] = {0.8414709848078965, 0.5331684399140229, 0.31098359290718575, 0.17689218624615005, 0.09983341664682814, 0.056204499214692484, 0.03161750640243371, 0.01778185687966613,
                                       0.009999833334166664, 0.005623383613960186, 0.0031622723897082477, 0.0017782784728035289, 0.0009999998333333417, 0.0005623412955523593, 0.0003162277607463752, 0.00017782794006665676};
__device__ __forceinline__ void e3_norm_rows(const bf16* __restrict__ QA, const bf16* __restrict__ CKVR, const float* __restrict__ kvg, bf16* __restrict__ QN, bf16* __restrict__ CKV, float* __restrict__ nckv  ,
                                             int gw, int ngw, int lane) {
    const f32x4 g0 = *(const f32x4*)(kvg + 8 * lane), g1 = *(const f32x4*)(kvg + 8 * lane + 4);
    for (int rb = gw; rb < MT; rb += 4 * ngw) {
        v4u wq[4], wc[4];
#pragma unroll
        for (int t = 0; t < 4; ++t) { const int row = rb + t * ngw; if (row < MT) { wq[t] = *(const v4u*)(QA + (size_t)row * 512 + 8 * lane); wc[t] = *(const v4u*)(CKVR + (size_t)row * 512 + 8 * lane); } else { wq[t] = zero4(); wc[t] = wq[t]; } }
#pragma unroll
        for (int t = 0; t < 4; ++t) { const int row = rb + t * ngw; if (row >= MT) break;
            { const f32x4 a = unp_lo(wq[t]), b = unp_hi(wq[t]); const float ss = (a.x * a.x + a.y * a.y) + (a.z * a.z + a.w * a.w) + (b.x * b.x + b.y * b.y) + (b.z * b.z + b.w * b.w);
              const float rstd = __builtin_amdgcn_rsqf(wave_sum(ss) * (1.f / 512.f) + EPS);
              *(v4u*)(QN + (size_t)row * 512 + 8 * lane) = pack8(a * rstd, b * rstd); }
            { const f32x4 a = unp_lo(wc[t]), b = unp_hi(wc[t]); const float ss = (a.x * a.x + a.y * a.y) + (a.z * a.z + a.w * a.w) + (b.x * b.x + b.y * b.y) + (b.z * b.z + b.w * b.w);
              const float rstd = __builtin_amdgcn_rsqf(wave_sum(ss) * (1.f / 512.f) + EPS);
              const f32x4 y0 = a * rstd * g0, y1 = b * rstd * g1;
              *(v4u*)(CKV + (size_t)pg8::kvrow_of(row) * 512 + 8 * lane) = pack8(y0, y1);
              if (row < NPR) { float* op = nckv + (size_t)(row >> 8) * (2 * 256 * 512) + (row & 255) * 512 + 8 * lane; *(f32x4*)op = y0; *(f32x4*)(op + 4) = y1; } } }
    }
}
__device__ __forceinline__ void e3_cache_rows(const float* __restrict__ cckv  , const float* __restrict__ ckpe  ,
                                              bf16* __restrict__ CKV, bf16* __restrict__ KPE, int gw, int ngw, int lane) {
    for (int r = gw; r < 8 * 512; r += ngw) { const int b = r >> 9, j = r & 511; const size_t kvr = (size_t)NPR + (size_t)b * KVS + j;
        const float* sp = cckv + (size_t)b * (2 * 512 * 512) + (size_t)j * 512 + 8 * lane;
        *(v4u*)(CKV + kvr * 512 + 8 * lane) = pack8(*(const f32x4*)sp, *(const f32x4*)(sp + 4));
        if (lane < 8) { const float* kp = ckpe + (size_t)b * (2 * 512 * 64) + (size_t)j * 64 + 8 * lane; *(v4u*)(KPE + kvr * 64 + 8 * lane) = pack8(*(const f32x4*)kp, *(const f32x4*)(kp + 4)); } }
}
__device__ __forceinline__ void e3_conv_fix(const bf16* __restrict__ U1B, const bf16* __restrict__ PPB, const float* __restrict__ cw  , bf16* __restrict__ MIX, int gw, int ngw, int lane) {
    for (int k = gw; k < MT / 8; k += ngw) { const int g = k >> 1, top = k & 1, row = 16 * g + (top ? 15 : 0);
        const bool hp = row < NPR ? (row & 255) != 0 : ((row - NPR) & 4095) != 0, hn = row < NPR ? (row & 255) != 255 : ((row - NPR) & 4095) != 4095;
        const bf16* pu_ = U1B + (size_t)k * 2048; const bf16* p1_ = PPB + ((size_t)g * 4 + (top ? 3 : 0)) * 2048;
        const bf16* p0_ = top ? PPB + ((size_t)g * 4 + 2) * 2048 : PPB + ((size_t)(g - 1) * 4 + 3) * 2048;
        const bf16* p2_ = top ? PPB + ((size_t)(g + 1) * 4 + 0) * 2048 : PPB + ((size_t)g * 4 + 1) * 2048;
        const bool l0 = top || hp, l2 = !top || hn;
#pragma unroll
        for (int it = 0; it < 4; ++it) { const int c = 8 * lane + 512 * it;
            const v4u pu = *(const v4u*)(pu_ + c), p1 = *(const v4u*)(p1_ + c); v4u p0 = zero4(), p2 = zero4();
            if (l0) p0 = *(const v4u*)(p0_ + c); if (l2) p2 = *(const v4u*)(p2_ + c);
            const f32x4 w0a = *(const f32x4*)(cw + c), w0b = *(const f32x4*)(cw + c + 4), w1a = *(const f32x4*)(cw + 2048 + c), w1b = *(const f32x4*)(cw + 2048 + c + 4), w2a = *(const f32x4*)(cw + 4096 + c), w2b = *(const f32x4*)(cw + 4096 + c + 4);
            const f32x4 ya = unp_lo(pu) * (w0a * unp_lo(p0) + w1a * unp_lo(p1) + w2a * unp_lo(p2)), yb = unp_hi(pu) * (w0b * unp_hi(p0) + w1b * unp_hi(p1) + w2b * unp_hi(p2));
            *(v4u*)(MIX + (size_t)row * 4096 + c) = pack8(ya, yb); }
    }
}
__device__ __forceinline__ void final_rows(const bf16* __restrict__ xb, float* __restrict__ xo, const float* __restrict__ g, int gw, int ngw, int lane) {
    for (int rb = gw; rb < MT; rb += 2 * ngw) { v4u v[2][4];
#pragma unroll
        for (int t = 0; t < 2; ++t) { const int row = rb + t * ngw < MT ? rb + t * ngw : rb;
#pragma unroll
            for (int j = 0; j < 4; ++j) v[t][j] = *(const v4u*)(xb + (size_t)row * DM + 8 * lane + 512 * j); }
#pragma unroll
        for (int t = 0; t < 2; ++t) { const int row = rb + t * ngw; if (row >= MT) break; float* xr = xo + (size_t)row * DM; float ss = 0.f; f32x4 xa[4], xc[4];
#pragma unroll
            for (int j = 0; j < 4; ++j) { xa[j] = unp_lo(v[t][j]); xc[j] = unp_hi(v[t][j]);
                ss += (xa[j].x * xa[j].x + xa[j].y * xa[j].y) + (xa[j].z * xa[j].z + xa[j].w * xa[j].w) + (xc[j].x * xc[j].x + xc[j].y * xc[j].y) + (xc[j].z * xc[j].z + xc[j].w * xc[j].w); }
            const float rstd = __builtin_amdgcn_rsqf(wave_sum(ss) * (1.f / DM) + EPS);
#pragma unroll
            for (int j = 0; j < 4; ++j) { const int c = 8 * lane + 512 * j; *(f32x4*)(xr + c) = xa[j] * rstd * *(const f32x4*)(g + c); *(f32x4*)(xr + c + 4) = xc[j] * rstd * *(const f32x4*)(g + c + 4); } } }
}
__device__ __forceinline__ void sg_phase(LAS unsigned char* lds, int vcu, int G, const bf16* __restrict__ VR, const float* __restrict__ stats, const float* __restrict__ lng, const float* __restrict__ lnb,
                                         const bf16* __restrict__ WsB  , const float* __restrict__ bs  , bf16* __restrict__ UG) {
    int tid_ = threadIdx.x; asm volatile("" : "+v"(tid_));
    const int tid = tid_, wid = __builtin_amdgcn_readfirstlane(tid >> 6), lane = tid & 63, r32 = lane & 31, hi = lane >> 5;
    constexpr int NUNITS = 288 * 8;
    if (vcu >= NUNITS) return;
    const int nU = (NUNITS - vcu + G - 1) / G, nS = 2 * nU;
    LAS f32x2* ST = (LAS f32x2*)(lds + 65536);
    for (int r = tid; r < nU * 128; r += 512) { const int c = (vcu + (r >> 7) * G) >> 3; const f32x4* sp = (const f32x4*)(stats + (size_t)(c * 128 + (r & 127)) * 128); float s = 0.f, q = 0.f;
#pragma unroll 16
        for (int k = 0; k < 32; ++k) { const f32x4 v = sp[k]; s += v.x + v.z; q += v.y + v.w; }
        const float mean = s * (1.f / 4096.f), var = q * (1.f / 4096.f) - mean * mean; ST[r] = (f32x2){mean, __builtin_amdgcn_rsqf(var + EPS)}; }
    const int pb = wid & 3, dh = wid >> 2, q0 = tid >> 5, d = 8 * (tid & 31);
    v4u vr[8];
#define SG_LOAD_VR(s_) do { const int sn_ = (s_), un_ = vcu + (sn_ >> 1) * G; const bf16* vp_ = VR + (size_t)((un_ >> 3) * 128 + q0) * 4096 + (2 * (un_ & 7) + (sn_ & 1)) * 256 + d; \
        _Pragma("unroll") for (int k = 0; k < 8; ++k) vr[k] = *(const v4u*)(vp_ + (size_t)k * 16 * 4096); } while (0)
    SG_LOAD_VR(0);
    __syncthreads();
    for (int s = 0; s < nS; ++s) {
        const int u = vcu + (s >> 1) * G, c = u >> 3, g = 2 * (u & 7) + (s & 1), r0 = 128 * c;
        { const float* gp = lng + g * 256 + d; const float* bp = lnb + g * 256 + d; const f32x4 ga = *(const f32x4*)gp, gb = *(const f32x4*)(gp + 4), ba = *(const f32x4*)bp, bb = *(const f32x4*)(bp + 4);
#pragma unroll
          for (int k = 0; k < 8; ++k) { const int q = q0 + 16 * k; const f32x2 st = ST[(s >> 1) * 128 + q]; const v4u w = vr[k];
            const f32x4 ya = (unp_lo(w) - st.x) * st.y * ga + ba, yb = (unp_hi(w) - st.x) * st.y * gb + bb;
            *(LAS v4u*)(lds + ((q >> 6) * 2 + (d >> 7)) * 16384 + att::v_st(q & 63, d & 127)) = pack8(ya, yb); } }
        v4u ug[8]; bf16* up = UG + (size_t)(r0 + q0) * 4096 + g * 256 + d;
#pragma unroll
        for (int k = 0; k < 8; ++k) ug[k] = *(const v4u*)(up + (size_t)k * 16 * 4096);
        if (s + 1 < nS) SG_LOAD_VR(s + 1);
        bf16x8 afr[8];
        { const bf16* ap = WsB + ((size_t)(g * 128 + 32 * pb + r32)) * 128 + 8 * hi;
#pragma unroll
          for (int t = 0; t < 8; ++t) afr[t] = *(const bf16x8*)(ap + 16 * t); }
        float bsv[16];
#pragma unroll
        for (int r = 0; r < 16; ++r) bsv[r] = bs[g * 128 + 32 * pb + att::crow(r, hi)];
        __syncthreads();
        f32x16 od[4] = {};
#pragma unroll
        for (int qh = 0; qh < 2; ++qh) { const int vb = (int)(unsigned)(uintptr_t)(lds + (qh * 2 + dh) * 16384) + att::v_rd_base(lane);
            att::pv_d0(od, vb, afr[4 * qh + 0], afr[4 * qh + 1], afr[4 * qh + 2], afr[4 * qh + 3]); }
        __syncthreads();
#pragma unroll
        for (int r = 0; r < 16; ++r) { const int p = 32 * pb + att::crow(r, hi);
#pragma unroll
            for (int d0 = 0; d0 < 4; ++d0) *(LAS bf16*)(lds + p * 512 + (dh * 128 + d0 * 32 + r32) * 2) = (bf16)(cvt_pk_bf16(od[d0][r] + bsv[r], 0.f) & 0xffffu); }
        __syncthreads();
#pragma unroll
        for (int k = 0; k < 8; ++k) { const v4u a = *(const LAS v4u*)(lds + (q0 + 16 * k) * 512 + 2 * d), w = ug[k];
            v4u o; o.x = cvt_pk_bf16(bflo(a.x) * bflo(w.x), bfhi(a.x) * bfhi(w.x)); o.y = cvt_pk_bf16(bflo(a.y) * bflo(w.y), bfhi(a.y) * bfhi(w.y));
            o.z = cvt_pk_bf16(bflo(a.z) * bflo(w.z), bfhi(a.z) * bfhi(w.z)); o.w = cvt_pk_bf16(bflo(a.w) * bflo(w.w), bfhi(a.w) * bfhi(w.w));
            *(v4u*)(up + (size_t)k * 16 * 4096) = o; }
        __syncthreads();
    }
#undef SG_LOAD_VR
}

__device__ __forceinline__ void convert_even(const float* w_in, const float* w_qb, const float* w_kvb, const float* w_out, const float* qg, bf16* WEIN, bf16* WEQB, bf16* WEKVB, bf16* WEOUT, LAS float* scr, int w, int nw, int lane) {
    constexpr int I_IN = 32 * (EVEN_IN / 32), I_QB = 8 * 96, I_KVB = 8 * 128, I_OUT = 64 * 64;
    for (int it = w; it < I_IN + I_QB + I_KVB + I_OUT; it += nw) { int r = it;
        if (r < I_IN) { cvt_item(w_in, 2048, EVEN_IN, WEIN, DestEvenIn{}, (const float*)nullptr, scr, r, lane); continue; } r -= I_IN;
        if (r < I_QB) { cvt_item(w_qb, 512, 3072, WEQB, DestQb{}, qg, scr, r, lane); continue; } r -= I_QB;
        if (r < I_KVB) { cvt_item(w_kvb, 512, 4096, WEKVB, DestP32{}, (const float*)nullptr, scr, r, lane); continue; } r -= I_KVB;
        cvt_item(w_out, 4096, 2048, WEOUT, DestP32{}, (const float*)nullptr, scr, r, lane); }
    for (int q = w * 64 + lane; q < 192 * 2048 / 8; q += nw * 64) *(v4u*)(WEIN + (size_t)9280 * 2048 + (size_t)q * 8) = zero4();
}
__device__ __forceinline__ void convert_odd(const float* w_in, const float* w_out, const float* wsrc, bf16* WOIN, bf16* WOOUT, bf16* WOS, LAS float* scr, int w, int nw, int lane) {
    constexpr int I_IN = 32 * (ODD_IN / 32), I_OUT = 64 * 64;
    for (int it = w; it < I_IN + I_OUT; it += nw) { int r = it;
        if (r < I_IN) { cvt_item(w_in, 2048, ODD_IN, WOIN, DestOddIn{}, (const float*)nullptr, scr, r, lane); continue; } r -= I_IN;
        cvt_item(w_out, 4096, 2048, WOOUT, DestP32{}, (const float*)nullptr, scr, r, lane); }
    for (int q = w * 64 + lane; q < 16 * 128 * 128 / 8; q += nw * 64) *(v4u*)(WOS + (size_t)q * 8) = pack8(*(const f32x4*)(wsrc + (size_t)q * 8), *(const f32x4*)(wsrc + (size_t)q * 8 + 4));
}

constexpr int NPH = 26;
#ifndef MK_N_LAUNCHES
#define MK_N_LAUNCHES 1
#endif
struct Args { const float* in[23]; float* out; unsigned char* ws; int ph_lo, ph_hi; };
__global__ void __launch_bounds__(512, 2) fwd(Args args) {
    extern __shared__ __attribute__((aligned(16))) unsigned char lds_raw[];
    LAS unsigned char* lds = (LAS unsigned char*)lds_raw;
    volatile LAS unsigned* MISC = (volatile LAS unsigned*)(lds + MISC_OFF);
    const int tid0 = threadIdx.x, lane0 = tid0 & 63, wave = __builtin_amdgcn_readfirstlane(tid0 >> 6);
    const int G0 = gridDim.x, bx0 = blockIdx.x, vcu0 = (G0 % 8 == 0) ? (bx0 % 8) * (G0 / 8) + bx0 / 8 : bx0;
    for (int u = tid0; u < (LDS_BYTES - LDSCTL_OFF) / 4; u += 512) ((LAS unsigned*)(lds + LDSCTL_OFF))[u] = 0u;
    __syncthreads();
    XcdBarrier bar = xcd_barrier_post((unsigned*)(args.ws + WS_CTL) + CW_BAR, MISC + 8);
    const int lo = args.ph_lo, hi = args.ph_hi; (void)lo; (void)hi;
#ifndef PH_MASK
#define PH_MASK 0xFFFF
#endif
#define EN(b) (((PH_MASK) >> (b)) & 1)
#ifndef PROBE_DUP
#define PROBE_DUP 0
#endif
#define REPS(b) for (int rep_ = 0; rep_ < ((((PROBE_DUP) >> (b)) & 1) ? 2 : 1); ++rep_)
#if MK_N_LAUNCHES == 1
#define IN(k) true
#else
#define IN(k) (lo <= (k) && (k) < hi)
#endif
#define SEAM(k) do { if (IN((k) + 1)) { XcdBarrier b_ = bar; asm volatile("" : "+s"(b_.bar), "+s"(b_.x)); xcd_barrier(b_); } } while (0)
#define PHASE_Z() int z_ = 0; asm volatile("; phase" : "+s"(z_)); unsigned char* ws = args.ws + z_; int lane = lane0; asm volatile("" : "+v"(lane)); const int tid = wave * 64 + lane; \
    int G = G0, bx = bx0, vcu = vcu0; asm volatile("" : "+s"(G), "+s"(bx), "+s"(vcu)); const int gw = vcu * 8 + wave, ngw = G * 8; (void)tid; (void)gw; (void)ngw; (void)bx
#define INP(k) (args.in[(k) + z_])
#define XO ((float*)args.out + z_)
#define NEW_CKV (XO + (size_t)MT * DM)
#define NEW_KPE (NEW_CKV + (size_t)16 * 2 * 256 * 512)
#define MOD ((float*)(ws + WS_MOD))
#define ROPE ((float*)(ws + WS_ROPE))
#define WSP(off) ((bf16*)(ws + (off)))
#define CONVERT_EVEN(ii, w_, nw_) convert_even(INP(9) + (size_t)(ii) * 2048 * EVEN_IN, INP(12) + (size_t)(ii) * 512 * 3072, INP(14) + (size_t)(ii) * 512 * 4096, INP(15) + (size_t)(ii) * 4096 * 2048, INP(11) + (ii) * 512, \
        WSP(WE_IN), WSP(WE_QB), WSP(WE_KVB), WSP(WE_OUT), scr, (w_), (nw_), lane)
#define CONVERT_ODD(ii, w_, nw_) convert_odd(INP(16) + (size_t)(ii) * 2048 * ODD_IN, INP(21) + (size_t)(ii) * 4096 * 2048, INP(19) + (size_t)(ii) * 16 * 128 * 128, WSP(WO_IN), WSP(WO_OUT), WSP(WO_S), scr, (w_), (nw_), lane)
#define TAIL_WORKERS() const int R_ = 1152 % G, cw_ = R_ ? bx - R_ : bx, ncw_ = R_ ? G - R_ : G
    LAS float* scr = (LAS float*)(lds + wave * 16384);

    if (EN(0) && IN(0)) { PHASE_Z();
        for (int it = bx; it < 96; it += G) adaln_item(lds, INP(4), INP(5), INP(7), INP(8), MOD, it, tid);
        { const int cw_ = G > 96 ? bx - 96 : bx, ncw_ = G > 96 ? G - 96 : G; if (cw_ >= 0) CONVERT_EVEN(0, cw_ * 8 + wave, ncw_ * 8); }
        if (bx == G - 1 && tid < 16) { const double ct = ROPE_CT[tid], st = ROPE_ST[tid]; double cc = 1.0, ss = 0.0; float* rope = ROPE;
            for (int pos = 0; pos < 64; ++pos) { rope[(pos * 16 + tid) * 2] = (float)cc; rope[(pos * 16 + tid) * 2 + 1] = (float)ss; const double nc = cc * ct - ss * st; ss = ss * ct + cc * st; cc = nc; } }
        SEAM(0);
    }
    for (int lp = 0; lp < 2; ++lp) {
        const int pb = 1 + 12 * lp, i = lp;
        { const int l = 2 * lp;
        if (EN(1) && IN(pb + 0)) { PHASE_Z();
            REPS(1) {
            if (l == 0) modnorm_rows(INP(0), INP(1), XO, 1, INP(6) + (size_t)l * DM, MOD + (size_t)l * 9 * 6144, WSP(WS_HE), gw, ngw, lane);
            else modnorm_rows_bf(WSP(WS_XB), INP(6) + (size_t)l * DM, MOD + (size_t)l * 9 * 6144, WSP(WS_HE), gw, ngw, lane);
            }
            SEAM(pb + 0);
        }
        if (EN(2) && IN(pb + 1)) { PHASE_Z();
            REPS(2) {
            pg8::Gemm g{WSP(WS_HE), WSP(WE_IN), MT, EVEN_NV, 2048}; pg8::StaticOrder S; S.init(MT, EVEN_NV, G, bx);
            pg8::EpiEvenIn E{WSP(WS_MIX), WSP(WS_PPB), WSP(WS_U1B), WSP(WS_QA), WSP(WS_CKVR), WSP(WS_KPE), NEW_KPE + (size_t)i * 256 * 64, ROPE, INP(10) + (size_t)i * 3 * 2048};
            pg8::gemm_phase<pg8::EpiEvenIn, pg8::StaticOrder, true, true>(lds, g, S, E);
            }
            SEAM(pb + 1);
        }
        if (EN(3) && IN(pb + 2)) { PHASE_Z();
            REPS(3) {
            e3_norm_rows(WSP(WS_QA), WSP(WS_CKVR), INP(13) + i * 512, WSP(WS_QN), WSP(WS_CKV), NEW_CKV + (size_t)i * 256 * 512, gw, ngw, lane);
            e3_cache_rows(INP(2) + (size_t)i * 512 * 512, INP(3) + (size_t)i * 512 * 64, WSP(WS_CKV), WSP(WS_KPE), gw, ngw, lane);
            e3_conv_fix(WSP(WS_U1B), WSP(WS_PPB), INP(10) + (size_t)i * 3 * 2048, WSP(WS_MIX), gw, ngw, lane);
            }
            SEAM(pb + 2);
        }
        for (int hg = 0; hg < 2; ++hg) {
            if (EN(4) && IN(pb + 3 + 2 * hg)) { PHASE_Z();
            REPS(4) {
                { pg8::Gemm g{WSP(WS_QN), WSP(WE_QB) + (size_t)hg * 1536 * 512, MT, 1536, 512}; pg8::StaticOrder S; S.init(MT, 1536, G, bx); pg8::EpiQ E{WSP(WS_Q), ROPE};
                  pg8::gemm_phase<pg8::EpiQ, pg8::StaticOrder, true, true>(lds, g, S, E); }
                { pg8::Gemm g{WSP(WS_CKV), WSP(WE_KVB) + (size_t)hg * 2048 * 512, KVR, 2048, 512}; pg8::StaticOrder S; S.init(KVR, 2048, G, bx); pg8::EpiStore E{WSP(WS_KV), 2048};
                  pg8::gemm_phase<pg8::EpiStore, pg8::StaticOrder, true, true>(lds, g, S, E); }
            }
                SEAM(pb + 3 + 2 * hg);
            }
            if (EN(5) && IN(pb + 4 + 2 * hg)) { PHASE_Z();
            REPS(5) {
                const bf16* Qb = WSP(WS_Q); const unsigned char* KVb = ws + WS_KV; const unsigned char* KPEb = ws + WS_KPE; bf16* MIX = WSP(WS_MIX);
                for (int u = vcu; u < 1152; u += G) {
                    int b, hl, qrow0, kvrow0, NT;
                    if (u < 1024) { b = u >> 7; hl = (u >> 4) & 7; qrow0 = NPR + b * 4096 + (u & 15) * 256; kvrow0 = NPR + b * KVS; NT = 72; }
                    else { const int v = u - 1024; b = v >> 3; hl = v & 7; qrow0 = b * 256; kvrow0 = b * 256; NT = 4; }
                    const int h = hg * 8 + hl; const unsigned char* kvp = KVb + ((size_t)kvrow0 * 2048 + hl * 256) * 2;
                    att::unit(lds, Qb + (size_t)qrow0 * 1536 + hl * 192, 1536, kvp, kvp + 256, KPEb + (size_t)kvrow0 * 128, NT,
                              MIX + (size_t)qrow0 * 4096 + 2048 + h * 128, 4096, MIX + (size_t)qrow0 * 4096 + 2048 + h * 128, 4096);
                }
            }
                SEAM(pb + 4 + 2 * hg);
            }
        }
        if (EN(6) && IN(pb + 7)) { PHASE_Z();
            pg8::Gemm g{WSP(WS_MIX), WSP(WE_OUT), MT, 2048, 4096}; pg8::StaticOrder S; S.init(MT, 2048, G, bx);
            pg8::EpiResid E{INP(0), INP(1), WSP(WS_XB), XO, MOD + (size_t)l * 9 * 6144 + 4096, l == 0 ? 1 : 0, 0};
            pg8::gemm_phase<pg8::EpiResid, pg8::StaticOrder, true, true>(lds, g, S, E);
            { TAIL_WORKERS(); if (cw_ >= 0) CONVERT_ODD(i, cw_ * 8 + wave, ncw_ * 8); }
            SEAM(pb + 7);
        }
        }
        { const int l = 2 * lp + 1;
        if (EN(7) && IN(pb + 8)) { PHASE_Z();
            REPS(7) {
            modnorm_rows_bf(WSP(WS_XB), INP(6) + (size_t)l * DM, MOD + (size_t)l * 9 * 6144, WSP(WS_HO), gw, ngw, lane);
            }
            SEAM(pb + 8);
        }
        if (EN(8) && IN(pb + 9)) { PHASE_Z();
            REPS(8) {
            pg8::Gemm g{WSP(WS_HO), WSP(WO_IN), MT, ODD_IN, 2048}; pg8::StaticOrder S; S.init(MT, ODD_IN, G, bx);
            pg8::EpiOddIn E{WSP(WS_UG), WSP(WS_VR), (float*)(ws + WS_STATS)};
            pg8::gemm_phase<pg8::EpiOddIn, pg8::StaticOrder, true, true>(lds, g, S, E);
            }
            SEAM(pb + 9);
        }
        if (EN(9) && IN(pb + 10)) { PHASE_Z();
            sg_phase(lds, vcu, G, WSP(WS_VR), (const float*)(ws + WS_STATS), INP(17) + (size_t)i * 4096, INP(18) + (size_t)i * 4096, WSP(WO_S), INP(20) + (size_t)i * 16 * 128, WSP(WS_UG));
            SEAM(pb + 10);
        }
        if (EN(10) && IN(pb + 11)) { PHASE_Z();
            pg8::Gemm g{WSP(WS_UG), WSP(WO_OUT), MT, 2048, 4096}; pg8::StaticOrder S; S.init(MT, 2048, G, bx);
            pg8::EpiResid E{INP(0), INP(1), WSP(WS_XB), XO, MOD + (size_t)l * 9 * 6144 + 4096, 0, 0};
            pg8::gemm_phase<pg8::EpiResid, pg8::StaticOrder, true, true>(lds, g, S, E);
            if (lp + 1 < 2) { TAIL_WORKERS(); if (cw_ >= 0) CONVERT_EVEN(i + 1, cw_ * 8 + wave, ncw_ * 8); }
            SEAM(pb + 11);
        }
        }
    }
    if (EN(11) && IN(25)) { PHASE_Z(); final_rows(WSP(WS_XB), XO, INP(22), gw, ngw, lane); }
#undef IN
#undef SEAM
}

extern "C" void kernel_launch(void* const* d_in, const int* in_sizes, int n_in, void* d_out, int out_size, void* d_ws, size_t ws_size, hipStream_t stream) {
    static int grid = 0;
    if (grid == 0) {
        if (n_in != 23 || in_sizes[0] != NPR * DM || in_sizes[1] != NSM * DM || out_size != MT * DM + 16 * 2 * 256 * 512 + 16 * 2 * 256 * 64 || ws_size < WS_END) {
            fprintf(stderr, "kernel_launch: shape mismatch (n_in %d, out %d, ws %zu, need %zu); nothing launched\n", n_in, out_size, ws_size, (size_t)WS_END); grid = -1; return; }
        int dev = 0, cus = 0, per_cu = 0;
        if (hipGetDevice(&dev) != hipSuccess || hipDeviceGetAttribute(&cus, hipDeviceAttributeMultiprocessorCount, dev) != hipSuccess) { grid = -1; return; }
        if (hipFuncSetAttribute((const void*)fwd, hipFuncAttributeMaxDynamicSharedMemorySize, LDS_BYTES) != hipSuccess) { fprintf(stderr, "kernel_launch: hipFuncSetAttribute failed\n"); grid = -1; return; }
        if (hipOccupancyMaxActiveBlocksPerMultiprocessor(&per_cu, (const void*)fwd, 512, LDS_BYTES) != hipSuccess || per_cu < 1) fprintf(stderr, "kernel_launch: occupancy query reports %d\n", per_cu);
        (void)hipGetLastError();
        grid = cus;
    }
    if (grid < 0) return;
    if (hipMemsetAsync((char*)d_ws + WS_CTL, 0, CTL_ZERO_BYTES, stream) != hipSuccess) return;
    Args a{};
    for (int i = 0; i < 23; ++i) a.in[i] = (const float*)d_in[i];
    a.out = (float*)d_out; a.ws = (unsigned char*)d_ws;
#if MK_N_LAUNCHES == 1
    a.ph_lo = 0; a.ph_hi = NPH;
    hipLaunchKernelGGL(fwd, dim3(grid), dim3(512), LDS_BYTES, stream, a);
#else
    for (int k = 0; k < NPH; ++k) { a.ph_lo = k; a.ph_hi = k + 1; hipLaunchKernelGGL(fwd, dim3(grid), dim3(512), LDS_BYTES, stream, a); }
#endif
    const hipError_t le = hipPeekAtLastError();
    if (le != hipSuccess) fprintf(stderr, "kernel_launch: launch failed: %s\n", hipGetErrorName(le));
}
```

Before: 13.14 ms.

## Split-K the tail tiles of residual output GEMMs to balance the last wave

Adds a TailSplitOrder scheduler that, for the 36864x2048 output-projection GEMMs on a 256-CU grid, runs the first 128 row-tiles normally. It splits the last 16 row-tiles into two K halves across all CUs, so the final partial wave is balanced. The second-half partials are gated and written to an fp32 pending buffer, which the following modnorm or final-norm pass adds back into the residual. The odd-weight conversion is moved earlier to the even input GEMM tail. The attention V-load prefetch is also reverted to load inside pv_part. The costs are extra fp32 traffic and reuse of workspace regions as pending buffers, which is only correct if those regions are free at that point.

After: 13.09 ms. Within noise of the previous version (-0.4%).

```diff
diff --git a/kernel.hip b/kernel.hip
--- a/kernel.hip
+++ b/kernel.hip
@@ -13,7 +13,7 @@
 __host__ __device__ __forceinline__ void stage_rc(int b, int& R, int& C) { const int st = b / 1024, sb = b % 1024, swz = sb ^ (((sb >> 9) & 1) << 5); R = (st >> 1) * 16 + swz / 64; C = (st & 1) * 32 + (swz % 64) / 2; }
 __host__ __device__ __forceinline__ int perm32(int rho) { const int n = rho >> 4, i = rho & 15; return 8 * (i >> 2) + 4 * n + (i & 3); }
 
-struct Unit { int pm, pn; };
+struct Unit { int pm, pn, kh; };
 struct Gemm { const bf16_t* A; const bf16_t* Bt; int M, N, K; };
 
 struct StaticOrder {
@@ -24,14 +24,26 @@
         const unsigned L = (unsigned)i * (unsigned)G + (unsigned)c; if (L >= (unsigned)nwg) return false;
         const unsigned xcd = L & 7u, off = L >> 3; const unsigned wgid = (xcd < r8 ? xcd * (q8 + 1u) : r8 * (q8 + 1u) + (xcd - r8) * q8) + off;
         const unsigned gid = (unsigned)(((unsigned long long)wgid * mnig) >> 32), rem = wgid - gid * nig;
-        u.pm = (int)(gid * WGM + (rem & (WGM - 1))); u.pn = (int)(rem / WGM); return true;
+        u.pm = (int)(gid * WGM + (rem & (WGM - 1))); u.pn = (int)(rem / WGM); u.kh = 0; return true;
     }
     __device__ __forceinline__ void a_ready(const Unit&) const {}
     __device__ __forceinline__ void done(const Unit&) const {}
 };
+struct TailSplitOrder {
+    StaticOrder s; int c; bool split;
+    __host__ __device__ void init(int M, int N, int G_, int c_, bool enable) { split = enable && G_ == 256 && M == 144 * BM && N == 8 * BM; c = c_; s.init(split ? 128 * BM : M, N, G_, c_); }
+    __host__ __device__ bool next(int i, Unit& u) const {
+        if (!split || i < 4) return s.next(i, u);
+        if (i > 4) return false;
+        const int t = c & 127, x = t & 7, j = t >> 3; u.pm = 128 + 2 * x + (j & 1); u.pn = j >> 1; u.kh = 1 + (c >> 7); return true;
+    }
+    __device__ __forceinline__ void a_ready(const Unit&) const {}
+    __device__ __forceinline__ void done(const Unit&) const {}
+};
+
 __device__ __forceinline__ unsigned cvt_pk_bf16(float lo, float hi) { unsigned r; asm volatile("v_cvt_pk_bf16_f32 %0, %1, %2" : "=v"(r) : "v"(lo), "v"(hi)); return r; }
 typedef float f32x2 __attribute__((ext_vector_type(2)));
-template <class Epi, class Sched, bool ALIGN_EPI = false, bool SP2 = false>
+template <class Epi, class Sched, bool ALIGN_EPI = false, bool SP2 = false, bool KSPLIT = false>
 __device__ __forceinline__ void gemm_phase(PG8_LAS unsigned char* lds, const Gemm g, const Sched& S, const Epi& E) {
     int tid_ = threadIdx.x; asm volatile("" : "+v"(tid_));
     const int tid = tid_, wid = __builtin_amdgcn_readfirstlane(tid >> 6), lane = tid & 63, wr = wid >> 2, wc = wid & 3, fr = lane & 15, fq = lane >> 4;
@@ -69,7 +81,8 @@
 #pragma unroll
                 for (int n = 0; n < 2; ++n) acc[a][b][m][n] = (f32x4){0.f, 0.f, 0.f, 0.f};
     bf16x8 At[4][2], B0[2][2], B1[2][2];
-    const char* cA = (const char*)g.A + (size_t)cur.pm * tstep; const char* cB = (const char*)g.Bt + (size_t)cur.pn * tstep;
+    const size_t k2 = (size_t)K;
+    const char* cA = (const char*)g.A + (size_t)cur.pm * tstep + (KSPLIT && cur.kh == 2 ? k2 : 0); const char* cB = (const char*)g.Bt + (size_t)cur.pn * tstep + (KSPLIT && cur.kh == 2 ? k2 : 0);
     S.a_ready(cur);
     if constexpr (SP2) {
         PG8_STAGE(PG8_SB(0, 0), cB, voffB); PG8_STAGE(PG8_SB(0, 1), cB + hstep, voffB); PG8_STAGE(PG8_SA(0, 0), cA, voffA); PG8_STAGE(PG8_SA(0, 1), cA + hstep, voffA);
@@ -86,9 +99,11 @@
     }
     for (;;) {
         const bool has_next = S.next(ui + 1, nxt);
-        const char* nA = has_next ? (const char*)g.A + (size_t)nxt.pm * tstep : cA; const char* nB = has_next ? (const char*)g.Bt + (size_t)nxt.pn * tstep : cB;
-        for (int t = 0; t < nt; t += 2) {
-            const bool last = (t == nt - 2);
+        const size_t nk = (KSPLIT && has_next && nxt.kh == 2) ? k2 : 0;
+        const char* nA = has_next ? (const char*)g.A + (size_t)nxt.pm * tstep + nk : cA; const char* nB = has_next ? (const char*)g.Bt + (size_t)nxt.pn * tstep + nk : cB;
+        const int ntu = (KSPLIT && cur.kh) ? (nt >> 1) : nt;
+        for (int t = 0; t < ntu; t += 2) {
+            const bool last = (t == ntu - 2);
             const char* a1 = cA + (size_t)(t + 1) * kstep;
             const char* a2 = last ? nA : cA + (size_t)(t + 2) * kstep; const char* b2 = last ? nB : cB + (size_t)(t + 2) * kstep;
             const char* a3 = a2 + kstep; const char* b3 = b2 + kstep;
@@ -186,6 +201,7 @@
 }
 
 constexpr int DM = 2048, NPR = 4096, NSM = 32768, MT = 36864, KVR = 40960, KVS = 4608;
+constexpr int PROW0 = MT - 4096;
 constexpr float EPS = 1e-6f;
 constexpr int EVEN_IN = 11328, EVEN_NV = 11520, ODD_IN = 12288;
 constexpr size_t MiB = 1u << 20;
@@ -201,6 +217,7 @@
 constexpr size_t WS_MIX = A0, WS_QN = A0 + 288 * MiB, WS_HE = A0 + 324 * MiB, WS_PPB = A0 + 468 * MiB, WS_U1B = A0 + 504 * MiB, WS_QA = A0 + 592 * MiB, WS_CKVR = A0 + 628 * MiB;
 constexpr size_t WS_Q = A0 + 324 * MiB, WS_KV = A0 + 432 * MiB;
 constexpr size_t WS_HO = 2 * MiB, WS_STATS = 146 * MiB, WS_VR = 164 * MiB, WS_UG = 452 * MiB;
+constexpr size_t WS_PEND_E = WS_HE, WS_PEND_O = WS_VR;
 constexpr size_t WS_XB = 815 * MiB;
 constexpr size_t WS_WO = 959 * MiB;
 constexpr size_t WO_IN = WS_WO, WO_OUT = WS_WO + 48 * MiB, WO_S = WS_WO + 64 * MiB;
@@ -274,29 +291,16 @@
 #undef QSTEP
 #undef LDK
 }
-__device__ __forceinline__ int v_st(int k, int c) { const int kk = (k & ~0xC) | ((k & 4) << 1) | ((k & 8) >> 1); return ((kk >> 3) * 4 + (c >> 5)) * 512 + ((kk & 7) * 32 + (c & 31)) * 2; }
-__device__ __forceinline__ int v_rd_base(int lane) { return ((lane & 3) << 3) | (((lane >> 2) & 3) << 6) | (((lane >> 4) & 1) << 5) | (((lane >> 5) & 1) << 8); }
-constexpr int v_rd_off(int d0, int ks, int half) { return d0 * 512 + ks * 4096 + half * 2048; }
-template <int OFF> __device__ __forceinline__ s16x4 tr_read(int vb) {
-  s16x4 r; asm volatile("ds_read_b64_tr_b16 %0, %1 offset:%2" : "=&v"(r) : "v"(vb), "i"(OFF) : "memory"); return r;
-}
-struct VGrp { s16x4 l0, h0, l1, h1, l2, h2, l3, h3; };
-template <int D0> __device__ __forceinline__ void v_load(VGrp& g, int vb) {
-  g.l0 = tr_read<v_rd_off(D0, 0, 0)>(vb); g.h0 = tr_read<v_rd_off(D0, 0, 1)>(vb); g.l1 = tr_read<v_rd_off(D0, 1, 0)>(vb); g.h1 = tr_read<v_rd_off(D0, 1, 1)>(vb);
-  g.l2 = tr_read<v_rd_off(D0, 2, 0)>(vb); g.h2 = tr_read<v_rd_off(D0, 2, 1)>(vb); g.l3 = tr_read<v_rd_off(D0, 3, 0)>(vb); g.h3 = tr_read<v_rd_off(D0, 3, 1)>(vb);
-}
 struct StepDma { const unsigned char* kn; const unsigned char* kp; const unsigned char* vp; LAS unsigned char* lk; LAS unsigned char* lv; unsigned okn, okp, ov; bool doK; };
 #define ATT_GLDS_(gp, lp) __builtin_amdgcn_global_load_lds((const unsigned*)(gp), (LAS unsigned*)(lp), 16, 0, 0)
 #define ATT_GLDS_AT(base, off, lp) do { unsigned o_ = (off); asm volatile("" : "+v"(o_)); __builtin_amdgcn_global_load_lds((const unsigned*)((base) + o_), (LAS unsigned*)(lp), 16, 0, 0); } while (0)
 template <int S> __device__ __forceinline__ void qkt_fin(f32x16& n0, f32x16& n1, int kbn, int kbp, const bf16x8* qr,
-                                                       f32x16& p0, f32x16& p1, float alpha, float& l_reg, bf16x8& pa0, bf16x8& pa1, bf16x8& pa2, bf16x8& pa3, const StepDma& dm, int vb, VGrp& va) {
+                                                       f32x16& p0, f32x16& p1, float alpha, float& l_reg, bf16x8& pa0, bf16x8& pa1, bf16x8& pa2, bf16x8& pa3, const StepDma& dm) {
   n0 = f32x16{}; n1 = f32x16{};
   bf16x8 f0[12], f1[12]; float s0, s1, s2, s3;
 #define LDK(d) do { if ((d) < 8) { const int a_ = kbn ^ ((d) << 5); f0[d] = lds_rd128<S * SLOT + KN_OFF>(a_); f1[d] = lds_rd128<S * SLOT + KN_OFF + 8192>(a_); } \
                     else { const int a_ = kbp ^ (((d) - 8) << 5); f0[d] = lds_rd128<S * SLOT + KP_OFF>(a_); f1[d] = lds_rd128<S * SLOT + KP_OFF + 4096>(a_); } } while (0)
 #define QSTEP(d0) do { if ((d0) + QK_PF < 12) LDK((d0) + QK_PF); lgkm_wait<2 * ((d0) + QK_PF < 12 ? QK_PF : 11 - (d0))>(); \
-    n0 = __builtin_amdgcn_mfma_f32_32x32x16_bf16(f0[d0], qr[d0], n0, 0, 0, 0); n1 = __builtin_amdgcn_mfma_f32_32x32x16_bf16(f1[d0], qr[d0], n1, 0, 0, 0); } while (0)
-#define QSTEPV(d0) do { lgkm_wait<2 * (11 - (d0)) + 8>();   \
     n0 = __builtin_amdgcn_mfma_f32_32x32x16_bf16(f0[d0], qr[d0], n0, 0, 0, 0); n1 = __builtin_amdgcn_mfma_f32_32x32x16_bf16(f1[d0], qr[d0], n1, 0, 0, 0); } while (0)
 #define EXP4(b) do { p1[b] = __builtin_amdgcn_exp2f(p1[b]); p1[b + 1] = __builtin_amdgcn_exp2f(p1[b + 1]); p1[b + 2] = __builtin_amdgcn_exp2f(p1[b + 2]); p1[b + 3] = __builtin_amdgcn_exp2f(p1[b + 3]); } while (0)
 #define SUM8(P, b) (((P[b] + P[b + 1]) + (P[b + 2] + P[b + 3])) + ((P[b + 4] + P[b + 5]) + (P[b + 6] + P[b + 7])))
@@ -318,15 +322,24 @@
   QSTEP(9); s3 = SUM8(p1, 8);
   { float ps = (s0 + s1) + (s2 + s3); auto rr = __builtin_amdgcn_permlane32_swap(__float_as_uint(ps), __float_as_uint(ps), false, false);
     ps = __uint_as_float(rr[0]) + __uint_as_float(rr[1]); l_reg = l_reg * alpha + ps; }
-  v_load<0>(va, vb);
-  QSTEPV(10); PK4(p1, 0, pa2);
-  QSTEPV(11); PK4(p1, 8, pa3);
-#undef QSTEPV
+  QSTEP(10); PK4(p1, 0, pa2);
+  QSTEP(11); PK4(p1, 8, pa3);
 #undef PK4
 #undef SUM8
 #undef EXP4
 #undef QSTEP
 #undef LDK
+}
+__device__ __forceinline__ int v_st(int k, int c) { const int kk = (k & ~0xC) | ((k & 4) << 1) | ((k & 8) >> 1); return ((kk >> 3) * 4 + (c >> 5)) * 512 + ((kk & 7) * 32 + (c & 31)) * 2; }
+__device__ __forceinline__ int v_rd_base(int lane) { return ((lane & 3) << 3) | (((lane >> 2) & 3) << 6) | (((lane >> 4) & 1) << 5) | (((lane >> 5) & 1) << 8); }
+constexpr int v_rd_off(int d0, int ks, int half) { return d0 * 512 + ks * 4096 + half * 2048; }
+template <int OFF> __device__ __forceinline__ s16x4 tr_read(int vb) {
+  s16x4 r; asm volatile("ds_read_b64_tr_b16 %0, %1 offset:%2" : "=&v"(r) : "v"(vb), "i"(OFF) : "memory"); return r;
+}
+struct VGrp { s16x4 l0, h0, l1, h1, l2, h2, l3, h3; };
+template <int D0> __device__ __forceinline__ void v_load(VGrp& g, int vb) {
+  g.l0 = tr_read<v_rd_off(D0, 0, 0)>(vb); g.h0 = tr_read<v_rd_off(D0, 0, 1)>(vb); g.l1 = tr_read<v_rd_off(D0, 1, 0)>(vb); g.h1 = tr_read<v_rd_off(D0, 1, 1)>(vb);
+  g.l2 = tr_read<v_rd_off(D0, 2, 0)>(vb); g.h2 = tr_read<v_rd_off(D0, 2, 1)>(vb); g.l3 = tr_read<v_rd_off(D0, 3, 0)>(vb); g.h3 = tr_read<v_rd_off(D0, 3, 1)>(vb);
 }
 template <int N> __device__ __forceinline__ void v_wait() { asm volatile("s_waitcnt lgkmcnt(%0)" :: "i"(N) : "memory"); SBAR(); }
 __device__ __forceinline__ void v_mma(f32x16& od, const VGrp& g, bf16x8 pa0, bf16x8 pa1, bf16x8 pa2, bf16x8 pa3) {
@@ -347,10 +360,10 @@
   v_wait<8>(); v_mma(o[2], a, pa0, pa1, pa2, pa3); SBAR();
   v_wait<0>(); v_mma(o[3], b, pa0, pa1, pa2, pa3);
 }
-__device__ __forceinline__ void pv_part(f32x16* o, int vb, VGrp& a  , bf16x8 pa0, bf16x8 pa1, bf16x8 pa2, bf16x8 pa3, f32x16& p0, f32x16& p1, float& m_reg, float& alpha) {
+__device__ __forceinline__ void pv_part(f32x16* o, int vb, bf16x8 pa0, bf16x8 pa1, bf16x8 pa2, bf16x8 pa3, f32x16& p0, f32x16& p1, float& m_reg, float& alpha) {
   constexpr float C = SCALE * 1.4426950408889634f;
-  VGrp b;
-  v_load<1>(b, vb);
+  VGrp a, b;
+  v_load<0>(a, vb); v_load<1>(b, vb);
   v_wait<8>(); v_mma(o[0], a, pa0, pa1, pa2, pa3);
   float pmax = fmaxf(p0[0], p0[1]);
 #pragma unroll
@@ -405,8 +418,8 @@
     _Pragma("unroll") for (int d = 0; d < 4; ++d) _Pragma("unroll") for (int r = 0; r < 16; ++r) o[d][r] *= al_l[crow(r, hi)]; } } while (0)
 #define STEP_END() do { asm volatile("s_waitcnt vmcnt(0)" ::: "memory"); ATT_BAR(); } while (0)
   f32x16 pA0, pA1, pB0, pB1; float mnA, mnB, alA, alB; bf16x8 pa0, pa1, pa2, pa3;
-#define STEP_QF(N0, N1, mnN, alN, P0, P1, alP, kslot, vbase, DM) do { VGrp va_; SBAR(); qkt_fin<kslot>(N0, N1, kbn, kbp, qr, P0, P1, alP, l_reg, pa0, pa1, pa2, pa3, DM, vbase, va_); SBAR(); \
-    pv_part(o, vbase, va_, pa0, pa1, pa2, pa3, N0, N1, m_reg, alN); SBAR(); RESC(alN); } while (0)
+#define STEP_QF(N0, N1, mnN, alN, P0, P1, alP, kslot, vbase, DM) do { SBAR(); qkt_fin<kslot>(N0, N1, kbn, kbp, qr, P0, P1, alP, l_reg, pa0, pa1, pa2, pa3, DM); SBAR(); \
+    pv_part(o, vbase, pa0, pa1, pa2, pa3, N0, N1, m_reg, alN); SBAR(); RESC(alN); } while (0)
 #define MK_DMA(jk, sk, jv, sv, dok) StepDma{Kn + (size_t)(jk) * (64 * 4096), Kp + (size_t)(jk) * (64 * 128), Vp + (size_t)(jv) * (64 * 4096), \
     lds + (sk) * SLOT + wid * 1024, lds + (sv) * SLOT + V_OFF + wid * 1024, offKn, offKp, offV, (dok)}
 #define MAINLOOP_QF() do { \
@@ -571,9 +584,20 @@
 };
 struct EpiResid {
     static constexpr bool PERM = false, AFTER_DRAIN = false;
-    const float* xp; const float* xs; bf16* xb; float* xo; const float* gate; int first, last;
+    const float* xp; const float* xs; bf16* xb; float* xo; const float* gate; int first, last; float* pend;
     __device__ __forceinline__ void operator()(const f32x4 (&acc)[2][2][4][2], const Unit& u, int wr, int wc, int fr, int fq) const {
         const int row0 = u.pm * BM + wr * 64 + fr, col0 = u.pn * BM + wc * 32 + 8 * fq;
+        if (u.kh == 2) {
+            const float* gq = gate + (size_t)8 * 6144 + col0;
+#pragma unroll
+            for (int bj = 0; bj < 2; ++bj) { const f32x4 g0 = *(const f32x4*)(gq + bj * HALF), g1 = *(const f32x4*)(gq + bj * HALF + 4);
+#pragma unroll
+                for (int ai = 0; ai < 2; ++ai)
+#pragma unroll
+                    for (int m = 0; m < 4; ++m) { float* pp = pend + (size_t)(row0 + ai * HALF + m * 16 - PROW0) * DM + col0 + bj * HALF;
+                        *(f32x4*)pp = g0 * acc[ai][bj][m][0]; *(f32x4*)(pp + 4) = g1 * acc[ai][bj][m][1]; } }
+            return;
+        }
         const int cr = u.pm < 16 ? 0 : 1 + ((u.pm - 16) >> 4);
         const float* xin = u.pm < 16 ? xp : xs - (size_t)NPR * DM;
         const float* gp = gate + (size_t)cr * 6144 + col0;
@@ -740,7 +764,7 @@
                 *(v2u*)(H + (size_t)row * DM + c) = pack4(v[t][j] * rstd * gg * (sc + 1.f) + sh); } }
     }
 }
-__device__ __forceinline__ void modnorm_rows_bf(const bf16* __restrict__ xb, const float* __restrict__ g, const float* __restrict__ mod  , bf16* __restrict__ H, int gw, int ngw, int lane) {
+__device__ __forceinline__ void modnorm_rows_bf(bf16* xb, const float* __restrict__ g, const float* __restrict__ mod  , bf16* __restrict__ H, int gw, int ngw, int lane, const float* pend = nullptr) {
     for (int rb = gw; rb < MT; rb += 2 * ngw) {
         v4u v[2][4];
 #pragma unroll
@@ -752,8 +776,13 @@
             const int cr = row < NPR ? 0 : 1 + ((row - NPR) >> 12);
             const float* md = mod + (size_t)cr * 6144; float ss = 0.f; f32x4 xa[4], xc[4];
 #pragma unroll
-            for (int j = 0; j < 4; ++j) { xa[j] = unp_lo(v[t][j]); xc[j] = unp_hi(v[t][j]);
-                ss += (xa[j].x * xa[j].x + xa[j].y * xa[j].y) + (xa[j].z * xa[j].z + xa[j].w * xa[j].w) + (xc[j].x * xc[j].x + xc[j].y * xc[j].y) + (xc[j].z * xc[j].z + xc[j].w * xc[j].w); }
+            for (int j = 0; j < 4; ++j) { xa[j] = unp_lo(v[t][j]); xc[j] = unp_hi(v[t][j]); }
+            if (pend && row >= PROW0) { const float* pr = pend + (size_t)(row - PROW0) * DM + 8 * lane;
+#pragma unroll
+                for (int j = 0; j < 4; ++j) { xa[j] += *(const f32x4*)(pr + 512 * j); xc[j] += *(const f32x4*)(pr + 512 * j + 4); *(v4u*)(xb + (size_t)row * DM + 8 * lane + 512 * j) = pack8(xa[j], xc[j]); } }
+#pragma unroll
+            for (int j = 0; j < 4; ++j)
+                ss += (xa[j].x * xa[j].x + xa[j].y * xa[j].y) + (xa[j].z * xa[j].z + xa[j].w * xa[j].w) + (xc[j].x * xc[j].x + xc[j].y * xc[j].y) + (xc[j].z * xc[j].z + xc[j].w * xc[j].w);
             const float rstd = __builtin_amdgcn_rsqf(wave_sum(ss) * (1.f / DM) + EPS);
 #pragma unroll
             for (int j = 0; j < 4; ++j) { const int c = 8 * lane + 512 * j;
@@ -834,7 +863,7 @@
             *(v4u*)(MIX + (size_t)row * 4096 + c) = pack8(ya, yb); }
     }
 }
-__device__ __forceinline__ void final_rows(const bf16* __restrict__ xb, float* __restrict__ xo, const float* __restrict__ g, int gw, int ngw, int lane) {
+__device__ __forceinline__ void final_rows(const bf16* __restrict__ xb, float* __restrict__ xo, const float* __restrict__ g, int gw, int ngw, int lane, const float* pend = nullptr) {
     for (int rb = gw; rb < MT; rb += 2 * ngw) { v4u v[2][4];
 #pragma unroll
         for (int t = 0; t < 2; ++t) { const int row = rb + t * ngw < MT ? rb + t * ngw : rb;
@@ -843,8 +872,13 @@
 #pragma unroll
         for (int t = 0; t < 2; ++t) { const int row = rb + t * ngw; if (row >= MT) break; float* xr = xo + (size_t)row * DM; float ss = 0.f; f32x4 xa[4], xc[4];
 #pragma unroll
-            for (int j = 0; j < 4; ++j) { xa[j] = unp_lo(v[t][j]); xc[j] = unp_hi(v[t][j]);
-                ss += (xa[j].x * xa[j].x + xa[j].y * xa[j].y) + (xa[j].z * xa[j].z + xa[j].w * xa[j].w) + (xc[j].x * xc[j].x + xc[j].y * xc[j].y) + (xc[j].z * xc[j].z + xc[j].w * xc[j].w); }
+            for (int j = 0; j < 4; ++j) { xa[j] = unp_lo(v[t][j]); xc[j] = unp_hi(v[t][j]); }
+            if (pend && row >= PROW0) { const float* pr = pend + (size_t)(row - PROW0) * DM + 8 * lane;
+#pragma unroll
+                for (int j = 0; j < 4; ++j) { xa[j] += *(const f32x4*)(pr + 512 * j); xc[j] += *(const f32x4*)(pr + 512 * j + 4); } }
+#pragma unroll
+            for (int j = 0; j < 4; ++j)
+                ss += (xa[j].x * xa[j].x + xa[j].y * xa[j].y) + (xa[j].z * xa[j].z + xa[j].w * xa[j].w) + (xc[j].x * xc[j].x + xc[j].y * xc[j].y) + (xc[j].z * xc[j].z + xc[j].w * xc[j].w);
             const float rstd = __builtin_amdgcn_rsqf(wave_sum(ss) * (1.f / DM) + EPS);
 #pragma unroll
             for (int j = 0; j < 4; ++j) { const int c = 8 * lane + 512 * j; *(f32x4*)(xr + c) = xa[j] * rstd * *(const f32x4*)(g + c); *(f32x4*)(xr + c + 4) = xc[j] * rstd * *(const f32x4*)(g + c + 4); } } }
@@ -990,6 +1024,7 @@
             pg8::EpiEvenIn E{WSP(WS_MIX), WSP(WS_PPB), WSP(WS_U1B), WSP(WS_QA), WSP(WS_CKVR), WSP(WS_KPE), NEW_KPE + (size_t)i * 256 * 64, ROPE, INP(10) + (size_t)i * 3 * 2048};
             pg8::gemm_phase<pg8::EpiEvenIn, pg8::StaticOrder, true, true>(lds, g, S, E);
             }
+            if (G == 256) { const int R_ = ((MT / 256) * (EVEN_NV / 256)) % G, cw_ = R_ ? bx - R_ : -1, ncw_ = G - R_; if (cw_ >= 0) CONVERT_ODD(i, cw_ * 8 + wave, ncw_ * 8); }
             SEAM(pb + 1);
         }
         if (EN(3) && IN(pb + 2)) { PHASE_Z();
@@ -1026,17 +1061,17 @@
             }
         }
         if (EN(6) && IN(pb + 7)) { PHASE_Z();
-            pg8::Gemm g{WSP(WS_MIX), WSP(WE_OUT), MT, 2048, 4096}; pg8::StaticOrder S; S.init(MT, 2048, G, bx);
-            pg8::EpiResid E{INP(0), INP(1), WSP(WS_XB), XO, MOD + (size_t)l * 9 * 6144 + 4096, l == 0 ? 1 : 0, 0};
-            pg8::gemm_phase<pg8::EpiResid, pg8::StaticOrder, true, true>(lds, g, S, E);
-            { TAIL_WORKERS(); if (cw_ >= 0) CONVERT_ODD(i, cw_ * 8 + wave, ncw_ * 8); }
+            pg8::Gemm g{WSP(WS_MIX), WSP(WE_OUT), MT, 2048, 4096}; pg8::TailSplitOrder S; S.init(MT, 2048, G, bx, true);
+            pg8::EpiResid E{INP(0), INP(1), WSP(WS_XB), XO, MOD + (size_t)l * 9 * 6144 + 4096, l == 0 ? 1 : 0, 0, (float*)(ws + WS_PEND_E)};
+            pg8::gemm_phase<pg8::EpiResid, pg8::TailSplitOrder, true, true, true>(lds, g, S, E);
+            if (!S.split) { TAIL_WORKERS(); if (cw_ >= 0) CONVERT_ODD(i, cw_ * 8 + wave, ncw_ * 8); }
             SEAM(pb + 7);
         }
         }
         { const int l = 2 * lp + 1;
         if (EN(7) && IN(pb + 8)) { PHASE_Z();
             REPS(7) {
-            modnorm_rows_bf(WSP(WS_XB), INP(6) + (size_t)l * DM, MOD + (size_t)l * 9 * 6144, WSP(WS_HO), gw, ngw, lane);
+            modnorm_rows_bf(WSP(WS_XB), INP(6) + (size_t)l * DM, MOD + (size_t)l * 9 * 6144, WSP(WS_HO), gw, ngw, lane, G == 256 ? (const float*)(ws + WS_PEND_E) : nullptr);
             }
             SEAM(pb + 8);
         }
@@ -1053,15 +1088,15 @@
             SEAM(pb + 10);
         }
         if (EN(10) && IN(pb + 11)) { PHASE_Z();
-            pg8::Gemm g{WSP(WS_UG), WSP(WO_OUT), MT, 2048, 4096}; pg8::StaticOrder S; S.init(MT, 2048, G, bx);
-            pg8::EpiResid E{INP(0), INP(1), WSP(WS_XB), XO, MOD + (size_t)l * 9 * 6144 + 4096, 0, 0};
-            pg8::gemm_phase<pg8::EpiResid, pg8::StaticOrder, true, true>(lds, g, S, E);
+            pg8::Gemm g{WSP(WS_UG), WSP(WO_OUT), MT, 2048, 4096}; pg8::TailSplitOrder S; S.init(MT, 2048, G, bx, lp + 1 == 2);
+            pg8::EpiResid E{INP(0), INP(1), WSP(WS_XB), XO, MOD + (size_t)l * 9 * 6144 + 4096, 0, 0, (float*)(ws + WS_PEND_O)};
+            pg8::gemm_phase<pg8::EpiResid, pg8::TailSplitOrder, true, true, true>(lds, g, S, E);
             if (lp + 1 < 2) { TAIL_WORKERS(); if (cw_ >= 0) CONVERT_EVEN(i + 1, cw_ * 8 + wave, ncw_ * 8); }
             SEAM(pb + 11);
         }
         }
     }
-    if (EN(11) && IN(25)) { PHASE_Z(); final_rows(WSP(WS_XB), XO, INP(22), gw, ngw, lane); }
+    if (EN(11) && IN(25)) { PHASE_Z(); final_rows(WSP(WS_XB), XO, INP(22), gw, ngw, lane, G == 256 ? (const float*)(ws + WS_PEND_O) : nullptr); }
 #undef IN
 #undef SEAM
 }
```
